# Kernel optimization log

Measured on AMD Instinct MI355X. Metric: run time of the kernel, lower is better.

## Reference

```python
"""One inference step of a hybrid causal decoder trunk (DEPTH layers) for two request groups sharing one set of weights.

Layer pattern (pre-RMSNorm, plain residual adds, SwiGLU channel mixer after every token mixer, final RMSNorm):
  even layers: one combined input projection split into
      A = Conformer convolution module (GLU -> causal depthwise conv width 31 -> LayerNorm over channels -> swish), 512 ch
      B = stick-breaking attention (8 heads x 64, no softmax, no positions, strictly causal, per-head logit bias)
    outputs concatenated -> one output projection.
  odd layers: one combined input projection split into
      C = short gated convolution  B * conv3(C * x), 512 ch
      D = multi-scale causal pooling (4 groups, trailing windows 2/4/8/16, mean minus self, per-group linear, per-channel scale)
    outputs concatenated -> one output projection.

Inputs:
  x_prompt        (BATCH, SEQ, D_MODEL)        positions 0..SEQ-1
  x_sample        (DEC_BATCH, DEC_SEQ, D_MODEL) positions PAST_LEN..PAST_LEN+DEC_SEQ-1
  cache_k/cache_v (N_EVEN, N_POOL, PAGE_SIZE, SB_HEADS, SB_HEAD_DIM)  paged stick-breaking K/V
  state_conformer (N_EVEN, DEC_BATCH, CONV_WIDTH-1, CONV_DIM)   last GLU rows (conv input)
  state_shortconv (N_ODD, DEC_BATCH, SC_WIDTH-1, SC_DIM)        last C*x rows (conv input)
  state_pool      (N_ODD, DEC_BATCH, POOL_MAX-1, POOL_DIM)      last pooling-input rows
  page_table      (DEC_BATCH, N_PAGES) int32
  weights (see setup_inputs)

Returns tuple:
  y_prompt (BATCH, SEQ, D_MODEL), y_sample (DEC_BATCH, DEC_SEQ, D_MODEL),
  k_prompt, v_prompt (N_EVEN, BATCH, SEQ, SB_HEADS, SB_HEAD_DIM),
  k_sample, v_sample (N_EVEN, DEC_BATCH, DEC_SEQ, SB_HEADS, SB_HEAD_DIM),
  conformer_prompt (N_EVEN, BATCH, CONV_WIDTH-1, CONV_DIM), conformer_sample (N_EVEN, DEC_BATCH, CONV_WIDTH-1, CONV_DIM),
  shortconv_prompt (N_ODD, BATCH, SC_WIDTH-1, SC_DIM), shortconv_sample (N_ODD, DEC_BATCH, SC_WIDTH-1, SC_DIM),
  pool_prompt (N_ODD, BATCH, POOL_MAX-1, POOL_DIM), pool_sample (N_ODD, DEC_BATCH, POOL_MAX-1, POOL_DIM)
"""
import jax, jax.numpy as jnp
from jax import lax

D_MODEL = 1024
BATCH = 8
SEQ = 2048
DEPTH = 2
DEC_BATCH = 128
DEC_SEQ = 8
PAST_LEN = 2048
PAGE_SIZE = 128

CONV_DIM = D_MODEL // 2
CONV_WIDTH = 31
SB_HEADS = 8
SB_HEAD_DIM = 64
SB_DIM = SB_HEADS * SB_HEAD_DIM
SB_BIAS_INIT = -6.0
Q_BLOCK = 128
SC_DIM = D_MODEL // 2
SC_WIDTH = 3
POOL_DIM = D_MODEL // 2
POOL_WINDOWS = (2, 4, 8, 16)
POOL_GROUP = POOL_DIM // len(POOL_WINDOWS)
POOL_MAX = max(POOL_WINDOWS)
FFN_DIM = ((-(-8 * D_MODEL // 3) + 255) // 256) * 256
N_EVEN = (DEPTH + 1) // 2
N_ODD = DEPTH // 2
EPS = 1e-6


def rms_norm(x, g):
    xf = x.astype(jnp.float32)
    y = xf * lax.rsqrt(jnp.mean(xf * xf, axis=-1, keepdims=True) + EPS)
    return (y * g.astype(jnp.float32)).astype(x.dtype)


def layer_norm(x, g, b):
    xf = x.astype(jnp.float32)
    mu = jnp.mean(xf, axis=-1, keepdims=True)
    var = jnp.mean(jnp.square(xf - mu), axis=-1, keepdims=True)
    y = (xf - mu) * lax.rsqrt(var + EPS) * g.astype(jnp.float32) + b.astype(jnp.float32)
    return y.astype(x.dtype)


def causal_depthwise_conv(ext, w):
    c = ext.shape[-1]
    return lax.conv_general_dilated(ext, w[:, None, :].astype(ext.dtype), window_strides=(1,), padding='VALID',
                                    dimension_numbers=('NWC', 'WIO', 'NWC'), feature_group_count=c)


def stick_breaking_attention(q, k, v, bias, q_pos, k_pos):
    n, lq, h, dh = q.shape
    qb = min(Q_BLOCK, lq)
    nb = lq // qb
    scale = dh ** -0.5
    qs = q.reshape(n, nb, qb, h, dh).transpose(1, 0, 2, 3, 4)
    ps = q_pos.reshape(nb, qb)
    bias_f = bias.astype(jnp.float32)[None, :, None, None]

    def block(args):
        qblk, pblk = args
        z = jnp.einsum('nqhd,nkhd->nhqk', qblk, k, preferred_element_type=jnp.float32) * scale + bias_f
        mask = k_pos[None, :] < pblk[:, None]
        log_1m = jnp.where(mask, jax.nn.log_sigmoid(-z), 0.0)
        after = lax.cumsum(log_1m, axis=3, reverse=True) - log_1m
        logw = jnp.where(mask, jax.nn.log_sigmoid(z) + after, -jnp.inf)
        wgt = jnp.exp(logw)
        return jnp.einsum('nhqk,nkhd->nqhd', wgt.astype(v.dtype), v)

    out = lax.map(block, (qs, ps))
    return out.transpose(1, 0, 2, 3, 4).reshape(n, lq, h * dh)


def conformer_sb_mixer(hn, conv_prev, k_past, v_past, start, w_in, conv_w, conv_b, ln_g, ln_b, sb_bias, w_out):
    n, L, _ = hn.shape
    proj = hn @ w_in
    a_val, a_gate, q, k, v = jnp.split(
        proj, [CONV_DIM, 2 * CONV_DIM, 2 * CONV_DIM + SB_DIM, 2 * CONV_DIM + 2 * SB_DIM], axis=-1)
    glu = a_val * jax.nn.sigmoid(a_gate)
    ext = jnp.concatenate([conv_prev, glu], axis=1)
    a = causal_depthwise_conv(ext, conv_w) + conv_b
    a = jax.nn.silu(layer_norm(a, ln_g, ln_b))
    new_conv = ext[:, -(CONV_WIDTH - 1):]
    q = q.reshape(n, L, SB_HEADS, SB_HEAD_DIM)
    k = k.reshape(n, L, SB_HEADS, SB_HEAD_DIM)
    v = v.reshape(n, L, SB_HEADS, SB_HEAD_DIM)
    k_all = jnp.concatenate([k_past, k], axis=1)
    v_all = jnp.concatenate([v_past, v], axis=1)
    q_pos = start + jnp.arange(L, dtype=jnp.int32)
    k_pos = jnp.arange(k_all.shape[1], dtype=jnp.int32)
    b = stick_breaking_attention(q, k_all, v_all, sb_bias, q_pos, k_pos)
    out = jnp.concatenate([a, b], axis=-1) @ w_out
    return out, new_conv, k, v


def shortconv_pool_mixer(hn, sc_prev, pool_prev, start, w_in, sc_w, pool_w, pool_scale, w_out):
    n, L, _ = hn.shape
    proj = hn @ w_in
    gb, gc, xv, u = jnp.split(proj, [SC_DIM, 2 * SC_DIM, 3 * SC_DIM], axis=-1)
    ext = jnp.concatenate([sc_prev, gc * xv], axis=1)
    c = gb * causal_depthwise_conv(ext, sc_w)
    new_sc = ext[:, -(SC_WIDTH - 1):]
    p = POOL_MAX - 1
    pext = jnp.concatenate([pool_prev, u], axis=1)
    cs = jnp.pad(jnp.cumsum(pext.astype(jnp.float32), axis=1), ((0, 0), (1, 0), (0, 0)))
    pos = start + jnp.arange(L, dtype=jnp.int32)
    groups = []
    for gi, w in enumerate(POOL_WINDOWS):
        lo, hi = gi * POOL_GROUP, (gi + 1) * POOL_GROUP
        wsum = cs[:, p + 1:p + 1 + L, lo:hi] - cs[:, p + 1 - w:p + 1 - w + L, lo:hi]
        cnt = jnp.minimum(w, pos + 1).astype(jnp.float32)[None, :, None]
        groups.append(wsum / cnt)
    pooled = jnp.concatenate(groups, axis=-1).astype(u.dtype) - u
    pooled = pooled.reshape(n, L, len(POOL_WINDOWS), POOL_GROUP)
    d = jnp.einsum('nlgc,gcd->nlgd', pooled, pool_w).reshape(n, L, POOL_DIM) * pool_scale
    new_pool = pext[:, -p:]
    out = jnp.concatenate([c, d], axis=-1) @ w_out
    return out, new_sc, new_pool


def swiglu(h, w_in, w_out):
    g, u = jnp.split(h @ w_in, 2, axis=-1)
    return (jax.nn.silu(g) * u) @ w_out


def setup_inputs(seed: int = 0) -> dict:
    key = jax.random.key(seed)
    ks = jax.random.split(key, 32)
    n_pages = PAST_LEN // PAGE_SIZE
    n_pool = (5 * DEC_BATCH * n_pages + 3) // 4
    f32 = jnp.float32
    nrm = lambda k, shape, s: (jax.random.normal(k, shape, f32) * s).astype(f32)
    perm = jax.random.permutation(ks[7], n_pool)
    page_table = perm[:DEC_BATCH * n_pages].reshape(DEC_BATCH, n_pages).astype(jnp.int32)
    e_in = 2 * CONV_DIM + 3 * SB_DIM
    o_in = 3 * SC_DIM + POOL_DIM
    return {
        "x_prompt": nrm(ks[0], (BATCH, SEQ, D_MODEL), 1.0),
        "x_sample": nrm(ks[1], (DEC_BATCH, DEC_SEQ, D_MODEL), 1.0),
        "cache_k": nrm(ks[2], (N_EVEN, n_pool, PAGE_SIZE, SB_HEADS, SB_HEAD_DIM), 1.0),
        "cache_v": nrm(ks[3], (N_EVEN, n_pool, PAGE_SIZE, SB_HEADS, SB_HEAD_DIM), 1.0),
        "state_conformer": nrm(ks[4], (N_EVEN, DEC_BATCH, CONV_WIDTH - 1, CONV_DIM), 0.5),
        "state_shortconv": nrm(ks[5], (N_ODD, DEC_BATCH, SC_WIDTH - 1, SC_DIM), 1.0),
        "state_pool": nrm(ks[6], (N_ODD, DEC_BATCH, POOL_MAX - 1, POOL_DIM), 1.0),
        "page_table": page_table,
        "norm_mix_g": 1.0 + nrm(ks[8], (DEPTH, D_MODEL), 0.02),
        "norm_ffn_g": 1.0 + nrm(ks[9], (DEPTH, D_MODEL), 0.02),
        "norm_final_g": 1.0 + nrm(ks[10], (D_MODEL,), 0.02),
        "w_in_even": nrm(ks[11], (N_EVEN, D_MODEL, e_in), D_MODEL ** -0.5),
        "conv_a_w": nrm(ks[12], (N_EVEN, CONV_WIDTH, CONV_DIM), CONV_WIDTH ** -0.5),
        "conv_a_b": nrm(ks[13], (N_EVEN, CONV_DIM), 0.01),
        "ln_a_g": 1.0 + nrm(ks[14], (N_EVEN, CONV_DIM), 0.02),
        "ln_a_b": nrm(ks[15], (N_EVEN, CONV_DIM), 0.01),
        "sb_bias": SB_BIAS_INIT + nrm(ks[24], (N_EVEN, SB_HEADS), 0.5),
        "w_out_even": nrm(ks[16], (N_EVEN, CONV_DIM + SB_DIM, D_MODEL), (CONV_DIM + SB_DIM) ** -0.5),
        "w_in_odd": nrm(ks[17], (N_ODD, D_MODEL, o_in), D_MODEL ** -0.5),
        "conv_c_w": nrm(ks[18], (N_ODD, SC_WIDTH, SC_DIM), SC_WIDTH ** -0.5),
        "pool_w": nrm(ks[19], (N_ODD, len(POOL_WINDOWS), POOL_GROUP, POOL_GROUP), POOL_GROUP ** -0.5),
        "pool_scale": 1.0 + nrm(ks[20], (N_ODD, POOL_DIM), 0.1),
        "w_out_odd": nrm(ks[21], (N_ODD, SC_DIM + POOL_DIM, D_MODEL), (SC_DIM + POOL_DIM) ** -0.5),
        "w_ffn_in": nrm(ks[22], (DEPTH, D_MODEL, 2 * FFN_DIM), D_MODEL ** -0.5),
        "w_ffn_out": nrm(ks[23], (DEPTH, FFN_DIM, D_MODEL), FFN_DIM ** -0.5),
    }


def reference(x_prompt, x_sample, cache_k, cache_v, state_conformer, state_shortconv, state_pool, page_table,
              norm_mix_g, norm_ffn_g, norm_final_g, w_in_even, conv_a_w, conv_a_b, ln_a_g, ln_a_b, sb_bias,
              w_out_even, w_in_odd, conv_c_w, pool_w, pool_scale, w_out_odd, w_ffn_in, w_ffn_out):

    def trunk(x, start, conv_prev, k_past, v_past, sc_prev, pool_prev):
        h = x
        new_conv, new_k, new_v, new_sc, new_pool = [], [], [], [], []
        for layer in range(DEPTH):
            i = layer // 2
            hn = rms_norm(h, norm_mix_g[layer])
            if layer % 2 == 0:
                mix, c_new, k_new, v_new = conformer_sb_mixer(
                    hn, conv_prev(i), k_past(i), v_past(i), start, w_in_even[i], conv_a_w[i], conv_a_b[i],
                    ln_a_g[i], ln_a_b[i], sb_bias[i], w_out_even[i])
                new_conv.append(c_new)
                new_k.append(k_new)
                new_v.append(v_new)
            else:
                mix, s_new, p_new = shortconv_pool_mixer(
                    hn, sc_prev(i), pool_prev(i), start, w_in_odd[i], conv_c_w[i], pool_w[i], pool_scale[i],
                    w_out_odd[i])
                new_sc.append(s_new)
                new_pool.append(p_new)
            h = h + mix
            h = h + swiglu(rms_norm(h, norm_ffn_g[layer]), w_ffn_in[layer], w_ffn_out[layer])
        y = rms_norm(h, norm_final_g)
        return (y, jnp.stack(new_k), jnp.stack(new_v), jnp.stack(new_conv), jnp.stack(new_sc), jnp.stack(new_pool))

    bp, dt = x_prompt.shape[0], x_prompt.dtype
    y_p, k_p, v_p, conv_p, sc_p, pool_p = trunk(
        x_prompt, 0,
        lambda i: jnp.zeros((bp, CONV_WIDTH - 1, CONV_DIM), dt),
        lambda i: jnp.zeros((bp, 0, SB_HEADS, SB_HEAD_DIM), dt),
        lambda i: jnp.zeros((bp, 0, SB_HEADS, SB_HEAD_DIM), dt),
        lambda i: jnp.zeros((bp, SC_WIDTH - 1, SC_DIM), dt),
        lambda i: jnp.zeros((bp, POOL_MAX - 1, POOL_DIM), dt))

    bs = x_sample.shape[0]
    past_len = page_table.shape[1] * cache_k.shape[2]
    gather = lambda cache, i: cache[i][page_table].reshape(bs, past_len, SB_HEADS, SB_HEAD_DIM)
    y_s, k_s, v_s, conv_s, sc_s, pool_s = trunk(
        x_sample, past_len,
        lambda i: state_conformer[i],
        lambda i: gather(cache_k, i),
        lambda i: gather(cache_v, i),
        lambda i: state_shortconv[i],
        lambda i: state_pool[i])

    return (y_p, y_s, k_p, v_p, k_s, v_s, conv_p, conv_s, sc_p, sc_s, pool_p, pool_s)
```

## Files before the change

### kernel.hip

```cpp
#include <hip/hip_runtime.h>
#include <cstdio>
#include <cstdint>

namespace pg8 {
#define PG8_LAS __attribute__((address_space(3)))
typedef unsigned short bf16_t;
typedef short bf16x8 __attribute__((ext_vector_type(8)));
typedef float f32x4 __attribute__((ext_vector_type(4)));
typedef unsigned u32x4 __attribute__((ext_vector_type(4)));
constexpr int BM = 256, BK = 64, HALF = 128, HTB = HALF * BK * 2  , STAGE_BYTES = 8 * HTB, NXCD = 8, WGM = 8;

__host__ __device__ __forceinline__ int lds_byte(int r, int c) { const int st = (r >> 4) * 2 + (c >> 5), rr = r & 15, cc = c & 31, ob = rr * 64 + cc * 2; return st * 1024 + (ob ^ (((ob >> 9) & 1) << 5)); }
__host__ __device__ __forceinline__ void stage_rc(int b, int& R, int& C) { const int st = b / 1024, sb = b % 1024, swz = sb ^ (((sb >> 9) & 1) << 5); R = (st >> 1) * 16 + swz / 64; C = (st & 1) * 32 + (swz % 64) / 2; }
__host__ __device__ __forceinline__ int perm32(int rho) { const int n = rho >> 4, i = rho & 15; return 8 * (i >> 2) + 4 * n + (i & 3); }

struct Unit { int pm, pn, i; };
struct Gemm { const bf16_t* A; const bf16_t* Bt; int M, N, K; };

struct StaticOrder {
    int nM, nN, nwg, G, c;
    __host__ __device__ void init(int M, int N, int G_, int c_) { nM = M / BM; nN = N / BM; nwg = nM * nN; G = G_; c = c_; }
    __host__ __device__ bool next(int i, Unit& u) const {
        const long L = (long)i * G + c; if (L >= nwg) return false;
        int wgid = (int)L; { const int q = nwg / NXCD, r = nwg % NXCD, xcd = wgid % NXCD, off = wgid / NXCD; wgid = (xcd < r ? xcd * (q + 1) : r * (q + 1) + (xcd - r) * q) + off; }
        const int nig = WGM * nN, gid = wgid / nig, fm = gid * WGM, gsz = (nM - fm) < WGM ? (nM - fm) : WGM;
        u.pm = fm + ((wgid % nig) % gsz); u.pn = (wgid % nig) / gsz; u.i = i; return true;
    }
    __device__ __forceinline__ void a_ready(const Unit&) const {}
    __device__ __forceinline__ void done(const Unit&) const {}
};

__device__ __forceinline__ unsigned cvt_pk_bf16(float lo, float hi) { unsigned r; asm volatile("v_cvt_pk_bf16_f32 %0, %1, %2" : "=v"(r) : "v"(lo), "v"(hi)); return r; }
typedef float f32x2 __attribute__((ext_vector_type(2)));
typedef unsigned u32x4e __attribute__((ext_vector_type(4)));
constexpr int NROWS_P = 16384;
constexpr float RMS_EPS = 1e-6f;
constexpr size_t XMiB = 1u << 20, XWS_STATS = 50 * XMiB, XWS_XN = 52 * XMiB, XWS_GLU = 86 * XMiB, XWS_Q = 103 * XMiB, XWS_K = 120 * XMiB, XWS_V = 137 * XMiB, XWS_AB = 154 * XMiB, XWS_ACT = 188 * XMiB, XWS_LO = 282 * XMiB;
constexpr size_t XO_KP = (size_t)17408 * 1024, XO_VP = XO_KP + (size_t)16384 * 512, XO_KS = XO_VP + (size_t)16384 * 512, XO_VS = XO_KS + (size_t)1024 * 512;
constexpr float XQSCALE = 0.125f * 1.4426950408889634f;
constexpr int RS_OFF = 131072, RS_SLOTS = 8;
template <class Sched> __device__ __forceinline__ void prefetch_rowscale(PG8_LAS unsigned char* lds, const float* stats, const Sched& S, int tid, int wid) {
    PG8_LAS float* T = (PG8_LAS float*)(lds + RS_OFF);
    const int r = tid & 255, sh = wid >> 2;
    f32x4 v[4][4]; bool ok[4];
#pragma unroll
    for (int j = 0; j < 4; ++j) { Unit u{0, 0, 0}; ok[j] = S.next(2 * j + sh, u); const int pm = ok[j] ? u.pm : 0;
        const f32x4* p = (const f32x4*)(stats + (size_t)(pm * BM + r) * 16);
        v[j][0] = p[0]; v[j][1] = p[1]; v[j][2] = p[2]; v[j][3] = p[3]; }
#pragma unroll
    for (int j = 0; j < 4; ++j) { const f32x4 a = v[j][0], b = v[j][1], c = v[j][2], d = v[j][3];
        const float s = ((a[0] + a[1]) + (a[2] + a[3])) + ((b[0] + b[1]) + (b[2] + b[3])) + ((c[0] + c[1]) + (c[2] + c[3])) + ((d[0] + d[1]) + (d[2] + d[3]));
        if (ok[j]) T[(2 * j + sh) * 256 + r] = 1.0f / sqrtf(s * (1.0f / 1024.0f) + RMS_EPS); }
    __syncthreads();
}
__device__ __forceinline__ void load_rowscale(float (&rs)[2][4], PG8_LAS const unsigned char* lds, const Unit& u, int wr, int fr) {
    const PG8_LAS float* T = (const PG8_LAS float*)(lds + RS_OFF) + (u.i & (RS_SLOTS - 1)) * 256;
#pragma unroll
    for (int ai = 0; ai < 2; ++ai)
#pragma unroll
        for (int m = 0; m < 4; ++m) rs[ai][m] = T[ai * HALF + wr * 64 + m * 16 + fr];
}
__device__ __forceinline__ float sigmoidf_(float x) { return __builtin_amdgcn_rcpf(1.0f + __builtin_amdgcn_exp2f(-1.4426950408889634f * x)); }
__device__ __forceinline__ f32x4 sigmoid4(const f32x4 x) { const f32x4 t = x * -1.4426950408889634f; const f32x4 e = {__builtin_amdgcn_exp2f(t[0]), __builtin_amdgcn_exp2f(t[1]), __builtin_amdgcn_exp2f(t[2]), __builtin_amdgcn_exp2f(t[3])};
    const f32x4 d = e + 1.0f; return (f32x4){__builtin_amdgcn_rcpf(d[0]), __builtin_amdgcn_rcpf(d[1]), __builtin_amdgcn_rcpf(d[2]), __builtin_amdgcn_rcpf(d[3])}; }
__device__ __forceinline__ u32x4e pack8(const f32x4 a, const f32x4 b) { u32x4e w; w.x = cvt_pk_bf16(a[0], a[1]); w.y = cvt_pk_bf16(a[2], a[3]); w.z = cvt_pk_bf16(b[0], b[1]); w.w = cvt_pk_bf16(b[2], b[3]); return w; }

struct EpiInEven {
    static constexpr bool PERM = true, AFTER_DRAIN = false, INIT_ACC = false, ROWSCALE = true;
    unsigned char* ws; float* out; PG8_LAS unsigned char* lds;
    __device__ __forceinline__ void operator()(const f32x4 (&acc)[2][2][4][2], const Unit& u, int wr, int wc, int fr, int fq) const {
        const float* stats = (const float*)(ws + XWS_STATS); bf16_t* GLU = (bf16_t*)(ws + XWS_GLU); bf16_t* Q = (bf16_t*)(ws + XWS_Q); bf16_t* Kb = (bf16_t*)(ws + XWS_K); bf16_t* Vb = (bf16_t*)(ws + XWS_V);
        float* kp = out + XO_KP; float* vp = out + XO_VP; float* ks = out + XO_KS; float* vs = out + XO_VS; const float qscale = XQSCALE;
        float rs[2][4]; load_rowscale(rs, lds, u, wr, fr);
        const int pn = u.pn;
        if (pn < 4) {
#pragma unroll
            for (int ai = 0; ai < 2; ++ai)
#pragma unroll
                for (int m = 0; m < 4; ++m) { const int row = u.pm * BM + ai * HALF + wr * 64 + m * 16 + fr; const float r = rs[ai][m];
                    f32x4 o[2];
#pragma unroll
                    for (int n = 0; n < 2; ++n) { const f32x4 val = acc[ai][0][m][n] * r, gate = acc[ai][1][m][n] * r; o[n] = val * sigmoid4(gate); }
                    *(u32x4e*)(GLU + (size_t)row * 512 + pn * 128 + wc * 32 + 8 * fq) = pack8(o[0], o[1]); }
        } else {
            const int t = (pn - 4) >> 1, colt = ((pn - 4) & 1) * 256;
#pragma unroll
            for (int ai = 0; ai < 2; ++ai)
#pragma unroll
                for (int m = 0; m < 4; ++m) { const int row = u.pm * BM + ai * HALF + wr * 64 + m * 16 + fr; const float r = rs[ai][m];
#pragma unroll
                    for (int bj = 0; bj < 2; ++bj) { const int col = colt + bj * HALF + wc * 32 + 8 * fq;
                        f32x4 v0 = acc[ai][bj][m][0] * r, v1 = acc[ai][bj][m][1] * r;
                        if (t == 0) { v0 = v0 * qscale; v1 = v1 * qscale; *(u32x4e*)(Q + (size_t)row * 512 + col) = pack8(v0, v1); }
                        else { float* fo; bf16_t* bo;
                            if (t == 1) { fo = row < NROWS_P ? kp + (size_t)row * 512 : ks + (size_t)(row - NROWS_P) * 512; bo = Kb; }
                            else        { fo = row < NROWS_P ? vp + (size_t)row * 512 : vs + (size_t)(row - NROWS_P) * 512; bo = Vb; }
                            *(f32x4*)(fo + col) = v0; *(f32x4*)(fo + col + 4) = v1; *(u32x4e*)(bo + (size_t)row * 512 + col) = pack8(v0, v1); } } }
        }
    }
};
struct EpiInOdd {
    static constexpr bool PERM = true, AFTER_DRAIN = false, INIT_ACC = false, ROWSCALE = true;
    unsigned char* ws; PG8_LAS unsigned char* lds;
    __device__ __forceinline__ void operator()(const f32x4 (&acc)[2][2][4][2], const Unit& u, int wr, int wc, int fr, int fq) const {
        const float* stats = (const float*)(ws + XWS_STATS); bf16_t* GB = (bf16_t*)(ws + XWS_GLU); bf16_t* CX = (bf16_t*)(ws + XWS_Q); bf16_t* U = (bf16_t*)(ws + XWS_K);
        float rs[2][4]; load_rowscale(rs, lds, u, wr, fr);
        const int pn = u.pn;
        if (pn >= 2 && pn < 6) {
#pragma unroll
            for (int ai = 0; ai < 2; ++ai)
#pragma unroll
                for (int m = 0; m < 4; ++m) { const int row = u.pm * BM + ai * HALF + wr * 64 + m * 16 + fr; const float r2 = rs[ai][m] * rs[ai][m];
                    const f32x4 o0 = acc[ai][0][m][0] * acc[ai][1][m][0] * r2, o1 = acc[ai][0][m][1] * acc[ai][1][m][1] * r2;
                    *(u32x4e*)(CX + (size_t)row * 512 + (pn - 2) * 128 + wc * 32 + 8 * fq) = pack8(o0, o1); }
        } else {
            bf16_t* O = pn < 2 ? GB : U; const int colt = (pn & 1) * 256;
#pragma unroll
            for (int ai = 0; ai < 2; ++ai)
#pragma unroll
                for (int m = 0; m < 4; ++m) { const int row = u.pm * BM + ai * HALF + wr * 64 + m * 16 + fr; const float r = rs[ai][m];
#pragma unroll
                    for (int bj = 0; bj < 2; ++bj) *(u32x4e*)(O + (size_t)row * 512 + colt + bj * HALF + wc * 32 + 8 * fq) = pack8(acc[ai][bj][m][0] * r, acc[ai][bj][m][1] * r); }
        }
    }
};
struct EpiFfn {
    static constexpr bool PERM = true, AFTER_DRAIN = false, INIT_ACC = false, ROWSCALE = true;
    unsigned char* ws; PG8_LAS unsigned char* lds;
    __device__ __forceinline__ void operator()(const f32x4 (&acc)[2][2][4][2], const Unit& u, int wr, int wc, int fr, int fq) const {
        const float* stats = (const float*)(ws + XWS_STATS); bf16_t* ACT = (bf16_t*)(ws + XWS_ACT);
        float rs[2][4]; load_rowscale(rs, lds, u, wr, fr);
#pragma unroll
        for (int ai = 0; ai < 2; ++ai)
#pragma unroll
            for (int m = 0; m < 4; ++m) { const int row = u.pm * BM + ai * HALF + wr * 64 + m * 16 + fr; const float r = rs[ai][m];
                f32x4 o[2];
#pragma unroll
                for (int n = 0; n < 2; ++n) { const f32x4 g = acc[ai][0][m][n] * r, uu = acc[ai][1][m][n] * r; o[n] = g * sigmoid4(g) * uu; }
                *(u32x4e*)(ACT + (size_t)row * 2816 + u.pn * 128 + wc * 32 + 8 * fq) = pack8(o[0], o[1]); }
    }
};
__device__ __forceinline__ float bf_lo_(unsigned w) { return __builtin_bit_cast(float, w << 16); }
__device__ __forceinline__ float bf_hi_(unsigned w) { return __builtin_bit_cast(float, w & 0xffff0000u); }
__device__ __forceinline__ void split8(const f32x4 x0, const f32x4 x1, u32x4e& hi, u32x4e& lo) {
    hi = pack8(x0, x1);
    const f32x4 r0 = {x0[0] - bf_lo_(hi.x), x0[1] - bf_hi_(hi.x), x0[2] - bf_lo_(hi.y), x0[3] - bf_hi_(hi.y)}, r1 = {x1[0] - bf_lo_(hi.z), x1[1] - bf_hi_(hi.z), x1[2] - bf_lo_(hi.w), x1[3] - bf_hi_(hi.w)};
    lo = pack8(r0, r1);
}
__device__ __forceinline__ void join8(const u32x4e hi, const u32x4e lo, f32x4& x0, f32x4& x1) {
    x0 = (f32x4){bf_lo_(hi.x) + bf_lo_(lo.x), bf_hi_(hi.x) + bf_hi_(lo.x), bf_lo_(hi.y) + bf_lo_(lo.y), bf_hi_(hi.y) + bf_hi_(lo.y)};
    x1 = (f32x4){bf_lo_(hi.z) + bf_lo_(lo.z), bf_hi_(hi.z) + bf_hi_(lo.z), bf_lo_(hi.w) + bf_lo_(lo.w), bf_hi_(hi.w) + bf_hi_(lo.w)};
}
template <bool BASE_F32, bool RLO = true, bool WLO = true> struct EpiRes {
    static constexpr bool PERM = true, AFTER_DRAIN = false, INIT_ACC = true, ROWSCALE = false;
    unsigned char* ws; const float* base_p; const float* base_s;
    __device__ __forceinline__ void init(f32x4 (&acc)[2][2][4][2], const Unit& u, int wr, int wc, int fr, int fq) const {
        const int col0 = u.pn * BM + wc * 32 + 8 * fq;
        const bf16_t* HI = (const bf16_t*)(ws + XWS_XN); const bf16_t* LO = (const bf16_t*)(ws + XWS_LO);
#pragma unroll
        for (int ai = 0; ai < 2; ++ai)
#pragma unroll
            for (int m = 0; m < 4; ++m) { const int row = u.pm * BM + ai * HALF + wr * 64 + m * 16 + fr;
                if constexpr (BASE_F32) { const float* b = row < NROWS_P ? base_p + (size_t)row * 1024 : base_s + (size_t)(row - NROWS_P) * 1024;
#pragma unroll
                    for (int bj = 0; bj < 2; ++bj) { acc[ai][bj][m][0] = __builtin_nontemporal_load((const f32x4*)(b + col0 + bj * HALF)); acc[ai][bj][m][1] = __builtin_nontemporal_load((const f32x4*)(b + col0 + bj * HALF + 4)); }
                } else {
#pragma unroll
                    for (int bj = 0; bj < 2; ++bj) { const size_t o = (size_t)row * 1024 + col0 + bj * HALF;
                        if constexpr (RLO) join8(*(const u32x4e*)(HI + o), *(const u32x4e*)(LO + o), acc[ai][bj][m][0], acc[ai][bj][m][1]);
                        else { const u32x4e hi = *(const u32x4e*)(HI + o); acc[ai][bj][m][0] = (f32x4){bf_lo_(hi.x), bf_hi_(hi.x), bf_lo_(hi.y), bf_hi_(hi.y)}; acc[ai][bj][m][1] = (f32x4){bf_lo_(hi.z), bf_hi_(hi.z), bf_lo_(hi.w), bf_hi_(hi.w)}; } } } }
    }
    __device__ __forceinline__ void operator()(const f32x4 (&acc)[2][2][4][2], const Unit& u, int wr, int wc, int fr, int fq) const {
        bf16_t* HI = (bf16_t*)(ws + XWS_XN); bf16_t* LO = (bf16_t*)(ws + XWS_LO); float* stats = (float*)(ws + XWS_STATS);
        const int col0 = u.pn * BM + wc * 32 + 8 * fq;
#pragma unroll
        for (int ai = 0; ai < 2; ++ai)
#pragma unroll
            for (int m = 0; m < 4; ++m) { const int row = u.pm * BM + ai * HALF + wr * 64 + m * 16 + fr; float ss = 0.f;
#pragma unroll
                for (int bj = 0; bj < 2; ++bj) { const size_t o = (size_t)row * 1024 + col0 + bj * HALF;
                    const f32x4 x0 = acc[ai][bj][m][0], x1 = acc[ai][bj][m][1];
                    ss += (x0[0] * x0[0] + x0[1] * x0[1]) + (x0[2] * x0[2] + x0[3] * x0[3]) + (x1[0] * x1[0] + x1[1] * x1[1]) + (x1[2] * x1[2] + x1[3] * x1[3]);
                    if constexpr (WLO) { u32x4e hi, lo; split8(x0, x1, hi, lo); *(u32x4e*)(HI + o) = hi; *(u32x4e*)(LO + o) = lo; } else *(u32x4e*)(HI + o) = pack8(x0, x1); }
                ss += __shfl_xor(ss, 16); ss += __shfl_xor(ss, 32);
                if (fq == 0) stats[(size_t)row * 16 + 4 * u.pn + wc] = ss; }
    }
};
using EpiRes0 = EpiRes<true, false, false>; using EpiResM = EpiRes<false, false, false>; using EpiResL = EpiRes<false, false, true>;

template <class Epi, class Sched, bool ALIGN_EPI = false, bool SP2 = false>
__device__ __forceinline__ void gemm_phase(PG8_LAS unsigned char* lds, const Gemm g, const Sched& S, const Epi& E, const int wid) {
    int lane_v; asm volatile("v_mbcnt_lo_u32_b32 %0, -1, 0\n\tv_mbcnt_hi_u32_b32 %0, -1, %0" : "=v"(lane_v)); const int lane = lane_v, tid = wid * 64 + lane, wr = wid >> 2, wc = wid & 3, fr = lane & 15, fq = lane >> 4;
    const int K = g.K, nt = K / BK;
    unsigned voffA[2], voffB[2];
#pragma unroll
    for (int i = 0; i < 2; ++i) { int R, C; stage_rc(tid * 16 + i * 8192, R, C); const int Rb = Epi::PERM ? ((R & ~31) + perm32(R & 31)) : R;
        voffA[i] = (unsigned)(R * K + C) * 2u; voffB[i] = (unsigned)(Rb * K + C) * 2u; }
    const size_t kstep = (size_t)(BK * 2);
    const size_t hstep = (size_t)HALF * K * 2;
    const size_t tstep = 2 * hstep;
    const unsigned ldsw = (unsigned)wid * 1024u;
    const int aoff = lds_byte(wr * 64 + fr, fq * 8), boff = lds_byte(wc * 32 + fr, fq * 8);
#define PG8_SA(b, h) (((b) * 2 + (h)) * HTB)
#define PG8_SB(b, h) ((4 + (b) * 2 + (h)) * HTB)
#define PG8_STAGE(bufoff, gbase, voff) do { _Pragma("unroll") for (int _i = 0; _i < 2; ++_i) \
        __builtin_amdgcn_global_load_lds((const unsigned*)((const char*)(gbase) + (voff)[_i]), (PG8_LAS unsigned*)(lds + (bufoff) + ldsw + _i * 8192), 16, 0, 0); } while (0)
#define PG8_LDA(dst, b, h) do { _Pragma("unroll") for (int m = 0; m < 4; ++m) _Pragma("unroll") for (int k = 0; k < 2; ++k) dst[m][k] = *(const PG8_LAS bf16x8*)(lds + PG8_SA(b, h) + aoff + m * 2048 + k * 1024); } while (0)
#define PG8_LDB(dst, b, h) do { _Pragma("unroll") for (int n = 0; n < 2; ++n) _Pragma("unroll") for (int k = 0; k < 2; ++k) dst[n][k] = *(const PG8_LAS bf16x8*)(lds + PG8_SB(b, h) + boff + n * 2048 + k * 1024); } while (0)
#define PG8_MMA(ai, bj, At, Bt) do { __builtin_amdgcn_s_setprio(1); _Pragma("unroll") for (int m = 0; m < 4; ++m) _Pragma("unroll") for (int n = 0; n < 2; ++n) _Pragma("unroll") for (int k = 0; k < 2; ++k) \
        acc[ai][bj][m][n] = __builtin_amdgcn_mfma_f32_16x16x32_bf16(Bt[n][k], At[m][k], acc[ai][bj][m][n], 0, 0, 0); __builtin_amdgcn_s_setprio(0); } while (0)
#define PG8_WAIT_V(n) asm volatile("s_waitcnt vmcnt(" #n ")" ::: "memory")
#define PG8_WAIT_L(n) asm volatile("s_waitcnt lgkmcnt(" #n ")" ::: "memory")
#define PG8_BAR __builtin_amdgcn_s_barrier()
#define PG8_SCHED __builtin_amdgcn_sched_barrier(0)
    Unit cur, nxt; int ui = 0;
    if (!S.next(0, cur)) return;
    f32x4 acc[2][2][4][2];
#pragma unroll
    for (int a = 0; a < 2; ++a)
#pragma unroll
        for (int b = 0; b < 2; ++b)
#pragma unroll
            for (int m = 0; m < 4; ++m)
#pragma unroll
                for (int n = 0; n < 2; ++n) acc[a][b][m][n] = (f32x4){0.f, 0.f, 0.f, 0.f};
    if constexpr (Epi::INIT_ACC) E.init(acc, cur, wr, wc, fr, fq);
    bf16x8 At[4][2], B0[2][2], B1[2][2];
    const char* cA = (const char*)g.A + (size_t)cur.pm * tstep; const char* cB = (const char*)g.Bt + (size_t)cur.pn * tstep;
    S.a_ready(cur);
    if constexpr (SP2) {
        PG8_STAGE(PG8_SB(0, 0), cB, voffB); PG8_STAGE(PG8_SB(0, 1), cB + hstep, voffB); PG8_STAGE(PG8_SA(0, 0), cA, voffA); PG8_STAGE(PG8_SA(0, 1), cA + hstep, voffA);
        if (wr == 1) PG8_BAR;
        PG8_WAIT_V(2); PG8_BAR;
        PG8_STAGE(PG8_SB(1, 0), cB + kstep, voffB); PG8_STAGE(PG8_SA(1, 0), cA + kstep, voffA); PG8_STAGE(PG8_SB(1, 1), cB + hstep + kstep, voffB);
        PG8_WAIT_V(6); PG8_BAR;
    } else {
        PG8_STAGE(PG8_SB(0, 0), cB, voffB); PG8_STAGE(PG8_SA(0, 0), cA, voffA); PG8_STAGE(PG8_SB(0, 1), cB + hstep, voffB); PG8_STAGE(PG8_SA(0, 1), cA + hstep, voffA);
        if (wr == 1) PG8_BAR;
        PG8_WAIT_V(4); PG8_BAR;
        PG8_STAGE(PG8_SB(1, 0), cB + kstep, voffB); PG8_STAGE(PG8_SA(1, 0), cA + kstep, voffA); PG8_STAGE(PG8_SB(1, 1), cB + hstep + kstep, voffB);
        PG8_WAIT_V(6); PG8_BAR;
    }
    for (;;) {
        const bool has_next = S.next(ui + 1, nxt);
        const char* nA = has_next ? (const char*)g.A + (size_t)nxt.pm * tstep : cA; const char* nB = has_next ? (const char*)g.Bt + (size_t)nxt.pn * tstep : cB;
        for (int t = 0; t < nt; t += 2) {
            const bool last = (t == nt - 2);
            const char* a1 = cA + (size_t)(t + 1) * kstep;
            const char* a2 = last ? nA : cA + (size_t)(t + 2) * kstep; const char* b2 = last ? nB : cB + (size_t)(t + 2) * kstep;
            const char* a3 = a2 + kstep; const char* b3 = b2 + kstep;
            if (last && has_next) S.a_ready(nxt);
            if constexpr (SP2) {
            PG8_LDB(B0, 0, 0); PG8_LDB(B1, 0, 1); PG8_SCHED; PG8_LDA(At, 0, 0); PG8_STAGE(PG8_SA(1, 1), a1 + hstep, voffA);
            PG8_WAIT_V(8); PG8_WAIT_L(0); PG8_BAR; PG8_MMA(0, 0, At, B0); PG8_MMA(0, 1, At, B1); PG8_BAR; PG8_SCHED;
            PG8_LDA(At, 0, 1); PG8_STAGE(PG8_SB(0, 0), b2, voffB); PG8_STAGE(PG8_SB(0, 1), b2 + hstep, voffB); PG8_STAGE(PG8_SA(0, 0), a2, voffA);
            PG8_WAIT_V(8); PG8_WAIT_L(0); PG8_BAR; PG8_MMA(1, 0, At, B0); PG8_MMA(1, 1, At, B1); PG8_BAR; PG8_SCHED;
            PG8_LDB(B0, 1, 0); PG8_LDB(B1, 1, 1); PG8_SCHED; PG8_LDA(At, 1, 0); PG8_STAGE(PG8_SA(0, 1), a2 + hstep, voffA);
            PG8_WAIT_V(8); PG8_WAIT_L(0); PG8_BAR; PG8_MMA(0, 0, At, B0); PG8_MMA(0, 1, At, B1); PG8_BAR; PG8_SCHED;
            PG8_LDA(At, 1, 1); PG8_STAGE(PG8_SB(1, 0), b3, voffB); PG8_STAGE(PG8_SB(1, 1), b3 + hstep, voffB); PG8_STAGE(PG8_SA(1, 0), a3, voffA);
            PG8_WAIT_V(8); PG8_WAIT_L(0); PG8_BAR; PG8_MMA(1, 0, At, B0); PG8_MMA(1, 1, At, B1); PG8_BAR; PG8_SCHED;
            } else {
            PG8_LDB(B0, 0, 0); PG8_SCHED; PG8_LDA(At, 0, 0); PG8_STAGE(PG8_SA(1, 1), a1 + hstep, voffA);
            PG8_WAIT_L(8); PG8_BAR; PG8_WAIT_L(0); PG8_MMA(0, 0, At, B0); PG8_BAR; PG8_SCHED;
            PG8_LDB(B1, 0, 1); PG8_STAGE(PG8_SB(0, 0), b2, voffB);
            PG8_BAR; PG8_WAIT_L(0); PG8_MMA(0, 1, At, B1); PG8_BAR;
            PG8_LDA(At, 0, 1); PG8_STAGE(PG8_SA(0, 0), a2, voffA);
            PG8_BAR; PG8_WAIT_L(0); PG8_MMA(1, 0, At, B0); PG8_BAR; PG8_SCHED;
            PG8_STAGE(PG8_SB(0, 1), b2 + hstep, voffB);
            PG8_WAIT_V(6); PG8_BAR; PG8_MMA(1, 1, At, B1); PG8_BAR;
            PG8_LDB(B0, 1, 0); PG8_SCHED; PG8_LDA(At, 1, 0); PG8_STAGE(PG8_SA(0, 1), a2 + hstep, voffA);
            PG8_WAIT_L(8); PG8_BAR; PG8_WAIT_L(0); PG8_MMA(0, 0, At, B0); PG8_BAR; PG8_SCHED;
            PG8_LDB(B1, 1, 1); PG8_STAGE(PG8_SB(1, 0), b3, voffB);
            PG8_BAR; PG8_WAIT_L(0); PG8_MMA(0, 1, At, B1); PG8_BAR;
            PG8_LDA(At, 1, 1); PG8_STAGE(PG8_SA(1, 0), a3, voffA);
            PG8_BAR; PG8_WAIT_L(0); PG8_MMA(1, 0, At, B0); PG8_BAR; PG8_SCHED;
            PG8_STAGE(PG8_SB(1, 1), b3 + hstep, voffB);
            PG8_WAIT_V(6); PG8_BAR; PG8_MMA(1, 1, At, B1); PG8_BAR;
            }
        }
        if constexpr (ALIGN_EPI) { if (wr == 0) PG8_BAR; }
        if constexpr (!Epi::AFTER_DRAIN) { E(acc, cur, wr, wc, fr, fq); S.done(cur); }
        if (!has_next) break;
#pragma unroll
        for (int a = 0; a < 2; ++a)
#pragma unroll
            for (int b = 0; b < 2; ++b)
#pragma unroll
                for (int m = 0; m < 4; ++m)
#pragma unroll
                    for (int n = 0; n < 2; ++n) acc[a][b][m][n] = (f32x4){0.f, 0.f, 0.f, 0.f};
        if constexpr (Epi::INIT_ACC) E.init(acc, nxt, wr, wc, fr, fq);
        cur = nxt; cA = nA; cB = nB; ++ui;
        if constexpr (ALIGN_EPI) { if (wr == 1) PG8_BAR; }
    }
    PG8_WAIT_V(0);
    if constexpr (!ALIGN_EPI) { if (wr == 0) PG8_BAR; }
    PG8_BAR;
    if constexpr (Epi::AFTER_DRAIN) { E.fused(acc, cur, wr, wc, fr, fq, lds, wid, lane); S.done(cur); }
#undef PG8_SA
#undef PG8_SB
#undef PG8_STAGE
#undef PG8_LDA
#undef PG8_LDB
#undef PG8_MMA
#undef PG8_WAIT_V
#undef PG8_WAIT_L
#undef PG8_BAR
#undef PG8_SCHED
}
}
constexpr int NWAVES = 8;
constexpr int DM = 1024, MP = 16384, MS = 1024, MT = MP + MS;
constexpr int SEQ = 2048, DSEQ = 8, NB = 8, NDB = 128, PAST = 2048, PAGE = 128, NPAGES = 16;
constexpr int CD_ = 512, CW = 31, NH = 8, HD = 64, FFN = 2816;
constexpr int N_IN_E = 2560, N_IN_O = 2048, N_FF = 2 * FFN;
constexpr float EPS = 1e-6f;
constexpr float LOG2E = 1.4426950408889634f;
constexpr float QSCALE = 0.125f * LOG2E;

constexpr size_t O_Y = 0, O_KP = (size_t)MT * DM, O_VP = O_KP + (size_t)MP * 512, O_KS = O_VP + (size_t)MP * 512, O_VS = O_KS + (size_t)MS * 512;
constexpr size_t O_CONVP = O_VS + (size_t)MS * 512, O_CONVS = O_CONVP + (size_t)NB * 30 * 512, O_SCP = O_CONVS + (size_t)NDB * 30 * 512, O_SCS = O_SCP + (size_t)NB * 2 * 512;
constexpr size_t O_POOLP = O_SCS + (size_t)NDB * 2 * 512, O_POOLS = O_POOLP + (size_t)NB * 15 * 512, O_END = O_POOLS + (size_t)NDB * 15 * 512;
static_assert(O_END == 38924288, "d_out map");

constexpr size_t MiB = 1u << 20;
constexpr size_t WS_CTL = 0, CTL_ZERO_BYTES = 64 * 1024;
constexpr size_t WS_WE_IN = 2 * MiB, WS_WE_OUT = 7 * MiB, WS_WO_IN = 9 * MiB, WS_WO_OUT = 13 * MiB, WS_WF_IN = 15 * MiB  , WS_WF_OUT = 37 * MiB  ;
constexpr size_t WS_POOLWT = 49 * MiB, WS_STATS = 50 * MiB, WS_XN = 52 * MiB, WS_GLU = 86 * MiB, WS_Q = 103 * MiB, WS_K = 120 * MiB, WS_V = 137 * MiB, WS_AB = 154 * MiB, WS_ACT = 188 * MiB, WS_LO = 282 * MiB, WS_END = 316 * MiB;
constexpr size_t WS_GB = WS_GLU, WS_CX = WS_Q, WS_U = WS_K, WS_CDD = WS_AB;
static_assert(WS_LO == pg8::XWS_LO && WS_LO + (size_t)MT * DM * 2 <= WS_END && WS_STATS == pg8::XWS_STATS && WS_XN == pg8::XWS_XN && WS_GLU == pg8::XWS_GLU && WS_Q == pg8::XWS_Q && WS_K == pg8::XWS_K && WS_V == pg8::XWS_V && WS_AB == pg8::XWS_AB && WS_ACT == pg8::XWS_ACT && O_KP == pg8::XO_KP && O_VS == pg8::XO_VS, "maps");
static_assert(WS_XN + (size_t)MT * DM * 2 <= WS_GLU && WS_GLU + (size_t)MT * 512 * 2 <= WS_Q && WS_AB + (size_t)MT * DM * 2 <= WS_ACT && WS_ACT + (size_t)MT * FFN * 2 <= WS_LO, "d_ws map");
constexpr int CW_BAR = 4096;
static_assert((CW_BAR + 3456) * 4 <= (int)CTL_ZERO_BYTES, "barrier words inside the zeroed region");

constexpr int RING_OFF = 0, RING_BYTES = 139264;
constexpr int LDSCTL_OFF = RING_BYTES, MISC_OFF = LDSCTL_OFF + 320;
constexpr int LDS_BYTES = 147456;
static_assert(MISC_OFF + 128 <= LDS_BYTES, "LDS map");

#define GAS __attribute__((address_space(1)))
#define LAS __attribute__((address_space(3)))
typedef unsigned short bf16;
typedef unsigned v4u __attribute__((ext_vector_type(4)));
typedef unsigned v2u __attribute__((ext_vector_type(2)));
typedef float f32x4 __attribute__((ext_vector_type(4)));
typedef float f32x2 __attribute__((ext_vector_type(2)));
typedef GAS unsigned gu32;
#define RLX_AGENT __ATOMIC_RELAXED, __HIP_MEMORY_SCOPE_AGENT
#define LDS_WAIT() asm volatile("s_waitcnt lgkmcnt(0)" ::: "memory")
#define VM_WAIT() asm volatile("s_waitcnt vmcnt(0)" ::: "memory")
__device__ __forceinline__ unsigned f2bf(float f) { unsigned u = __builtin_bit_cast(unsigned, f); return (u + 0x7fffu + ((u >> 16) & 1u)) >> 16; }
__device__ __forceinline__ unsigned pk2(float lo, float hi) { return f2bf(lo) | (f2bf(hi) << 16); }
__device__ __forceinline__ float bf2f(unsigned b) { return __builtin_bit_cast(float, b << 16); }
__device__ __forceinline__ float bflo(unsigned w) { return __builtin_bit_cast(float, w << 16); }
__device__ __forceinline__ float bfhi(unsigned w) { return __builtin_bit_cast(float, w & 0xffff0000u); }
__device__ __forceinline__ float ex2(float x) { return __builtin_amdgcn_exp2f(x); }
__device__ __forceinline__ float lg2(float x) { return __builtin_amdgcn_logf(x); }
__device__ __forceinline__ float sigm(float x) { return __builtin_amdgcn_rcpf(1.0f + ex2(-LOG2E * x)); }

#define XB_TMO      128
#define XB_XCNT(j)  (256  + 64 * (j))
#define XB_XSUB(j)  (1280 + 64 * (j))
#define XB_XGEN(j)  (2304 + 64 * (j))
#define XB_TOP      3328
#define XB_TOPGEN   3392
#define XCD_BAR_WORDS 3456
#define XB_SPIN_CAP (1u << 18)

__device__ __forceinline__ unsigned xb_ld(unsigned* p)              { return __hip_atomic_load(p, __ATOMIC_RELAXED, __HIP_MEMORY_SCOPE_AGENT); }
__device__ __forceinline__ unsigned xb_add(unsigned* p, unsigned v) { return __hip_atomic_fetch_add(p, v, __ATOMIC_RELAXED, __HIP_MEMORY_SCOPE_AGENT); }
__device__ __forceinline__ unsigned xb_xcc_id() { return (unsigned)__builtin_amdgcn_s_getreg((3 << 11) | 20) & 0xFu; }
#define XB_SPIN(cond, bar) do { unsigned _sp = 0; while (cond) { __builtin_amdgcn_s_sleep(1); \
    if ((++_sp & 255u) == 0u) { if (xb_ld(&(bar)[XB_TMO])) break; if (_sp > XB_SPIN_CAP) { atomicAdd(&(bar)[XB_TMO], 1u); break; } } } } while (0)

struct XcdBarrier {
    unsigned* bar; unsigned x; int wv;
    volatile LAS unsigned* st;
};

__device__ __forceinline__ bool xb_thread0(int wv) { unsigned l; asm volatile("v_mbcnt_lo_u32_b32 %0, -1, 0\n\tv_mbcnt_hi_u32_b32 %0, -1, %0" : "=v"(l)); return wv == 0 && l == 0u; }
__device__ __forceinline__ XcdBarrier xcd_barrier_post(unsigned* bar, volatile LAS unsigned* st, int wv) {
    XcdBarrier b; b.bar = bar; b.x = xb_xcc_id(); b.st = st; b.wv = wv;
    if (xb_thread0(wv)) (void)xb_add(&bar[XB_XCNT(b.x)], 1u);
    return b;
}
__device__ __forceinline__ void xcd_barrier_complete(unsigned* bar, unsigned x, unsigned& nloc, unsigned& nx) {
    const unsigned G = gridDim.x * gridDim.y * gridDim.z;
    unsigned sum, cnt, mine, sp = 0u;
    for (;;) {
        sum = 0u; cnt = 0u; mine = 0u;
#pragma unroll
        for (unsigned j = 0; j < 16; ++j) { const unsigned c = xb_ld(&bar[XB_XCNT(j)]); sum += c; cnt += (c > 0u) ? 1u : 0u; mine = (j == x) ? c : mine; }
        if (sum == G) break;
        __builtin_amdgcn_s_sleep(1);
        if ((++sp & 255u) == 0u) { if (xb_ld(&bar[XB_TMO])) break; if (sp > XB_SPIN_CAP) { atomicAdd(&bar[XB_TMO], 1u); break; } }
    }
    nloc = mine > 0u ? mine : 1u; nx = cnt > 0u ? cnt : 1u;
}

__device__ __forceinline__ void xcd_barrier(const XcdBarrier& b) {
    asm volatile("s_waitcnt vmcnt(0)" ::: "memory");
    __syncthreads();
    if (xb_thread0(b.wv)) {
        unsigned* bar = b.bar;
        __builtin_amdgcn_s_waitcnt(0);
        unsigned nloc = b.st[0], nx = b.st[1];
        if (nloc == 0u) { xcd_barrier_complete(bar, b.x, nloc, nx); b.st[0] = nloc; b.st[1] = nx; }
        const unsigned old = xb_add(&bar[XB_XSUB(b.x)], 1u);
        const unsigned gen = old / nloc;
        if (old + 1u == (gen + 1u) * nloc) {
            __builtin_amdgcn_fence(__ATOMIC_RELEASE, "agent");
            asm volatile("s_waitcnt vmcnt(0)" ::: "memory");
            const unsigned og = xb_add(&bar[XB_TOP], 1u);
            const unsigned tg = og / nx;
            if (og + 1u == (tg + 1u) * nx) xb_add(&bar[XB_TOPGEN], 1u);
            else XB_SPIN(xb_ld(&bar[XB_TOPGEN]) == tg, bar);
            __builtin_amdgcn_fence(__ATOMIC_ACQUIRE, "agent");
            xb_add(&bar[XB_XGEN(b.x)], 1u);
            asm volatile("s_waitcnt vmcnt(0)" ::: "memory");
        } else {
            XB_SPIN(xb_ld(&bar[XB_XGEN(b.x)]) == gen, bar);
            __builtin_amdgcn_fence(__ATOMIC_ACQUIRE, "agent");
            asm volatile("s_waitcnt vmcnt(0)" ::: "memory");
        }
    }
    __syncthreads();
}
namespace sba {
using bf16x8 = __attribute__((ext_vector_type(8))) short;
using s16x4 = __attribute__((ext_vector_type(4))) short;
using f32x16 = __attribute__((ext_vector_type(16))) float;
using u32x4 = __attribute__((ext_vector_type(4))) unsigned;
constexpr int NSLOT = 3, SLOTB = 8192, L_K = 0, L_V = NSLOT * SLOTB, L_OST = 2 * NSLOT * SLOTB, L_BYTES = L_OST + 8 * 4096;
constexpr int PQ = 512, PO = 1024;
__device__ __forceinline__ int crow(int r, int hi) { return (r & 3) + 8 * (r >> 2) + 4 * hi; }
__device__ __forceinline__ void glds16(const void* gbase  , unsigned voff  , unsigned lds_dst) { unsigned keep;
    asm volatile("s_mov_b32 %0, m0\n\ts_mov_b32 m0, %3\n\ts_nop 0\n\tglobal_load_lds_dwordx4 %1, %2\n\ts_mov_b32 m0, %0" : "=&s"(keep) : "v"(voff), "s"(gbase), "s"(lds_dst) : "memory"); }
__device__ __forceinline__ int fresh_lane() { int l; asm volatile("v_mbcnt_lo_u32_b32 %0, -1, 0\n\tv_mbcnt_hi_u32_b32 %0, -1, %0" : "=v"(l)); return l; }
typedef float f32x2_t __attribute__((ext_vector_type(2))); typedef __bf16 bf16x2_t __attribute__((ext_vector_type(2)));
__device__ __forceinline__ unsigned cvtpk(float lo, float hi) { f32x2_t v = {lo, hi}; bf16x2_t b = __builtin_convertvector(v, bf16x2_t); return __builtin_bit_cast(unsigned, b); }
#define SBA_WAIT_BAR(N) asm volatile("s_waitcnt vmcnt(" #N ") lgkmcnt(0)\n\ts_barrier" ::: "memory")
typedef __attribute__((address_space(3))) const char* lcp;
__device__ __forceinline__ void qkt(f32x16& p0, f32x16& p1, lcp Kslot, const bf16x8* qr, const f32x16& cin, int r32, int hi) {
    lcp kb = Kslot + hi * 1024 + r32 * 16;
#pragma unroll
    for (int d0 = 0; d0 < 4; ++d0) {
        const bf16x8 b0 = *(const __attribute__((address_space(3))) bf16x8*)(kb + d0 * 2048);
        const bf16x8 b1 = *(const __attribute__((address_space(3))) bf16x8*)(kb + d0 * 2048 + 512);
        if (d0 == 0) { p0 = __builtin_amdgcn_mfma_f32_32x32x16_bf16(b0, qr[0], cin, 0, 0, 0); p1 = __builtin_amdgcn_mfma_f32_32x32x16_bf16(b1, qr[0], cin, 0, 0, 0); }
        else { p0 = __builtin_amdgcn_mfma_f32_32x32x16_bf16(b0, qr[d0], p0, 0, 0, 0); p1 = __builtin_amdgcn_mfma_f32_32x32x16_bf16(b1, qr[d0], p1, 0, 0, 0); } }
}
__device__ __forceinline__ void pv(f32x16* o, int vb, bf16x8 pa0, bf16x8 pa1, bf16x8 pa2, bf16x8 pa3) {
#pragma unroll
    for (int d0 = 0; d0 < 2; ++d0) { s16x4 lo[4], hi[4];
#pragma unroll
        for (int ks = 0; ks < 4; ++ks) {
            asm volatile("ds_read_b64_tr_b16 %0,%1 offset:%c2" : "=&v"(lo[ks]) : "v"(vb), "i"(d0 * 4096 + ks * 1024) : "memory");
            asm volatile("ds_read_b64_tr_b16 %0,%1 offset:%c2" : "=&v"(hi[ks]) : "v"(vb), "i"(d0 * 4096 + ks * 1024 + 512) : "memory"); }
        asm volatile("s_waitcnt lgkmcnt(0)" ::: "memory"); __builtin_amdgcn_sched_barrier(0);
#define SBA_PK(k) (bf16x8){lo[k][0], lo[k][1], lo[k][2], lo[k][3], hi[k][0], hi[k][1], hi[k][2], hi[k][3]}
        o[d0] = __builtin_amdgcn_mfma_f32_32x32x16_bf16(pa0, SBA_PK(0), o[d0], 0, 0, 0);
        o[d0] = __builtin_amdgcn_mfma_f32_32x32x16_bf16(pa1, SBA_PK(1), o[d0], 0, 0, 0);
        o[d0] = __builtin_amdgcn_mfma_f32_32x32x16_bf16(pa2, SBA_PK(2), o[d0], 0, 0, 0);
        o[d0] = __builtin_amdgcn_mfma_f32_32x32x16_bf16(pa3, SBA_PK(3), o[d0], 0, 0, 0);
#undef SBA_PK
    }
}
__device__ __forceinline__ float sp2(float z) { return fmaxf(z, 0.f) + __builtin_amdgcn_logf(1.0f + __builtin_amdgcn_exp2f(-__builtin_fabsf(z))); }
template <bool BAND> __device__ __forceinline__ void sb_tile(f32x16& p0, f32x16& p1, float& A, u32x4 (&pw)[4], int kv0, int qabs, int hi, float hsel) {
    float s0[16], s1[16];
#pragma unroll
    for (int r = 0; r < 16; ++r) { s0[r] = sp2(p0[r]); s1[r] = sp2(p1[r]);
        if (BAND) { const int kv = kv0 + crow(r, hi); if (kv >= qabs) s0[r] = 0.f; if (kv + 32 >= qabs) s1[r] = 0.f; } }
    float glo[8], ghi[8];
#pragma unroll
    for (int g = 0; g < 4; ++g) {
        const float a = (s0[4 * g] + s0[4 * g + 1]) + (s0[4 * g + 2] + s0[4 * g + 3]), b = (s1[4 * g] + s1[4 * g + 1]) + (s1[4 * g + 2] + s1[4 * g + 3]);
        auto ra = __builtin_amdgcn_permlane32_swap(__float_as_uint(a), __float_as_uint(a), false, false);
        auto rb = __builtin_amdgcn_permlane32_swap(__float_as_uint(b), __float_as_uint(b), false, false);
        glo[g] = __uint_as_float(ra[0]); ghi[g] = __uint_as_float(ra[1]); glo[4 + g] = __uint_as_float(rb[0]); ghi[4 + g] = __uint_as_float(rb[1]); }
    float run = A;
#pragma unroll
    for (int G = 7; G >= 0; --G) {
        float c = run + hsel * ghi[G];
        if (G < 4) {
#pragma unroll
            for (int i = 3; i >= 0; --i) { c += s0[4 * G + i]; const float w = __builtin_amdgcn_exp2f(p0[4 * G + i] - c); p0[4 * G + i] = w; }
        } else {
#pragma unroll
            for (int i = 3; i >= 0; --i) { c += s1[4 * (G - 4) + i]; const float w = __builtin_amdgcn_exp2f(p1[4 * (G - 4) + i] - c); p1[4 * (G - 4) + i] = w; }
        }
        run += glo[G] + ghi[G];
    }
    A = run;
    if (BAND) {
#pragma unroll
        for (int r = 0; r < 16; ++r) { const int kv = kv0 + crow(r, hi); if (kv >= qabs) p0[r] = 0.f; if (kv + 32 >= qabs) p1[r] = 0.f; }
    }
#pragma unroll
    for (int k = 0; k < 2; ++k) {
        pw[k] = (u32x4){cvtpk(p0[8 * k], p0[8 * k + 1]), cvtpk(p0[8 * k + 2], p0[8 * k + 3]), cvtpk(p0[8 * k + 4], p0[8 * k + 5]), cvtpk(p0[8 * k + 6], p0[8 * k + 7])};
        pw[2 + k] = (u32x4){cvtpk(p1[8 * k], p1[8 * k + 1]), cvtpk(p1[8 * k + 2], p1[8 * k + 3]), cvtpk(p1[8 * k + 4], p1[8 * k + 5]), cvtpk(p1[8 * k + 6], p1[8 * k + 7])}; }
}
__device__ __forceinline__ void bar4(__attribute__((address_space(3))) unsigned* cnt, unsigned& target, int lane) {
    target += 4u;
    if (lane == 0) __hip_atomic_fetch_add((unsigned*)cnt, 1u, __ATOMIC_RELAXED, __HIP_MEMORY_SCOPE_WORKGROUP);
    for (unsigned sp = 0; *(volatile __attribute__((address_space(3))) unsigned*)cnt < target && sp < (1u << 22); ++sp) __builtin_amdgcn_s_sleep(1);
    asm volatile("" ::: "memory");
}
constexpr int L_BAR4 = L_OST + 8 * 4096;
template <int NW> __device__ __forceinline__ void unitT(int b, int h, int qb, const unsigned short* Q, const unsigned short* K, const unsigned short* V, unsigned short* O, float bias2,
                                     __attribute__((address_space(3))) unsigned char* shm, int wid, unsigned& btarget) {
    constexpr int QB = 32 * NW, PCS = 8 / NW;
    const int lane = fresh_lane(); const int r32 = lane & 31, hi = lane >> 5;
    const long rowbase = (long)b * 2048; const int q0 = qb * QB;
    const unsigned short* Qw = Q + (rowbase + q0 + wid * 32) * PQ + h * 64;
    const unsigned short* Kh = K + rowbase * PQ + h * 64; const unsigned short* Vh = V + rowbase * PQ + h * 64;
    const unsigned lds0 = (unsigned)(uintptr_t)shm;
    __attribute__((address_space(3))) unsigned* bcnt = (__attribute__((address_space(3))) unsigned*)(shm + L_BAR4);
    const unsigned koffL = (unsigned)(lane * PQ) * 2u, voffL = (unsigned)((lane >> 2) * PQ + (lane & 3) * 8) * 2u;
#define SBA_DMA(t, slot) do { _Pragma("unroll") for (int pc_ = 0; pc_ < PCS; ++pc_) { const int pc = wid + NW * pc_; \
        glds16(Kh + (long)(t) * 64 * PQ + pc * 8, koffL, (unsigned)__builtin_amdgcn_readfirstlane(lds0 + L_K + pc * 1024 + (slot))); \
        glds16(Vh + (long)(t) * 64 * PQ + (long)(16 * (pc & 3)) * PQ + (pc >> 2) * 32, voffL, (unsigned)__builtin_amdgcn_readfirstlane(lds0 + L_V + pc * 1024 + (slot))); } } while (0)
#define SBA_SYNC() do { if constexpr (NW == 8) { asm volatile("s_barrier" ::: "memory"); } else { bar4(bcnt, btarget, lane); } } while (0)
    const int vb0 = (int)(lds0 + L_V) + ((lane >> 4) & 1) * 32 + (lane & 3) * 8 + (4 * hi + ((lane & 15) >> 2)) * 64;
    const lcp shm3 = (lcp)shm;
    const int NT = (q0 + QB) / 64;
    bf16x8 qr[4];
#pragma unroll
    for (int d0 = 0; d0 < 4; ++d0) qr[d0] = *reinterpret_cast<const bf16x8*>(&Qw[(long)r32 * PQ + d0 * 16 + hi * 8]);
    SBA_DMA(NT - 1, 0); SBA_DMA(NT - 2, SLOTB);
    float A = 0.f; f32x16 o[2]; o[0] = f32x16{}; o[1] = f32x16{};
    f32x16 cin;
#pragma unroll
    for (int r = 0; r < 16; ++r) cin[r] = bias2;
    const int qabs = q0 + wid * 32 + r32, qmin = q0 + wid * 32;
    const float hsel = hi == 0 ? 1.f : 0.f;
    int slot = 0, slot2 = 2 * SLOTB;
    for (int i = 0; i < NT; ++i) {
        const int t = NT - 1 - i;
        if (i + 1 < NT) { if constexpr (NW == 8) asm volatile("s_waitcnt vmcnt(2) lgkmcnt(0)" ::: "memory"); else asm volatile("s_waitcnt vmcnt(4) lgkmcnt(0)" ::: "memory"); }
        else asm volatile("s_waitcnt vmcnt(0) lgkmcnt(0)" ::: "memory");
        SBA_SYNC();
        if (i + 2 < NT) SBA_DMA(t - 2, slot2);
        const int kv0 = 64 * t;
        if (kv0 < qmin + 31) {
            f32x16 p0, p1; u32x4 pw[4];
            qkt(p0, p1, shm3 + L_K + slot, qr, cin, r32, hi);
            if (kv0 + 63 >= qmin) sb_tile<true>(p0, p1, A, pw, kv0, qabs, hi, hsel); else sb_tile<false>(p0, p1, A, pw, kv0, qabs, hi, hsel);
            pv(o, vb0 + slot, __builtin_bit_cast(bf16x8, pw[0]), __builtin_bit_cast(bf16x8, pw[1]), __builtin_bit_cast(bf16x8, pw[2]), __builtin_bit_cast(bf16x8, pw[3]));
        }
        slot = slot == 2 * SLOTB ? 0 : slot + SLOTB; slot2 = slot2 == 2 * SLOTB ? 0 : slot2 + SLOTB;
    }
    unsigned short* Ow = O + (rowbase + q0 + wid * 32) * PO + h * 64;
    { const int lane = fresh_lane(); const int r32 = lane & 31, hi = lane >> 5; __attribute__((address_space(3))) unsigned short* stg = (__attribute__((address_space(3))) unsigned short*)(shm + L_OST) + wid * 2048;
#pragma unroll
        for (int r = 0; r < 16; ++r) { const int orow = crow(r, hi);
#pragma unroll
            for (int d0 = 0; d0 < 2; ++d0) stg[orow * 64 + d0 * 32 + r32] = (unsigned short)(cvtpk(o[d0][r], 0.f) & 0xffffu); }
        asm volatile("s_waitcnt lgkmcnt(0)" ::: "memory");
#pragma unroll
        for (int i = 0; i < 4; ++i) { const int row = i * 8 + (lane >> 3), ch = lane & 7; const u32x4 v = *(const __attribute__((address_space(3))) u32x4*)(stg + row * 64 + ch * 8); *(u32x4*)(Ow + (long)row * PO + ch * 8) = v; } }
    asm volatile("s_waitcnt lgkmcnt(0)" ::: "memory");
    SBA_SYNC();
#undef SBA_DMA
#undef SBA_SYNC
}
constexpr int P4_RK = 4, P4_RV = 5, P4_LV = P4_RK * SLOTB, P4_BAR = (P4_RK + P4_RV) * SLOTB, P4_BYTES = P4_BAR + 256;
__device__ __forceinline__ void unitP4(int b, int h, int qb, const unsigned short* Q, const unsigned short* K, const unsigned short* V, unsigned short* O, float bias2,
                                       __attribute__((address_space(3))) unsigned char* shm, int wid, unsigned& btarget) {
    const int lane = fresh_lane(); const int r32 = lane & 31, hi = lane >> 5;
    const long rowbase = (long)b * 2048; const int q0 = qb * 128;
    const unsigned short* Qw = Q + (rowbase + q0 + wid * 32) * PQ + h * 64;
    const unsigned short* Kh = K + rowbase * PQ + h * 64; const unsigned short* Vh = V + rowbase * PQ + h * 64;
    const unsigned lds0 = (unsigned)(uintptr_t)shm;
    __attribute__((address_space(3))) unsigned* bcnt = (__attribute__((address_space(3))) unsigned*)(shm + P4_BAR);
    const int NT = (q0 + 128) / 64;
#define P4_DMA(j, ks, vs) do { const long t_ = (long)(NT - 1 - (j)); const int ln_ = fresh_lane(); const unsigned koffL = (unsigned)(ln_ * PQ) * 2u, voffL = (unsigned)((ln_ >> 2) * PQ + (ln_ & 3) * 8) * 2u;     _Pragma("unroll") for (int pc_ = 0; pc_ < 2; ++pc_) { const int pc = wid + 4 * pc_; \
        glds16(Kh + t_ * 64 * PQ + pc * 8, koffL, (unsigned)__builtin_amdgcn_readfirstlane(lds0 + pc * 1024 + (ks))); \
        glds16(Vh + t_ * 64 * PQ + (long)(16 * (pc & 3)) * PQ + (pc >> 2) * 32, voffL, (unsigned)__builtin_amdgcn_readfirstlane(lds0 + P4_LV + pc * 1024 + (vs))); } } while (0)
#define P4_WAIT(i) do { if ((i) + 2 < NT) asm volatile("s_waitcnt vmcnt(4) lgkmcnt(0)" ::: "memory"); else asm volatile("s_waitcnt vmcnt(0) lgkmcnt(0)" ::: "memory"); bar4(bcnt, btarget, lane); } while (0)
    const int vb0 = (int)(lds0 + P4_LV) + ((lane >> 4) & 1) * 32 + (lane & 3) * 8 + (4 * hi + ((lane & 15) >> 2)) * 64;
    const lcp shm3 = (lcp)shm;
    bf16x8 qr[4];
#pragma unroll
    for (int d0 = 0; d0 < 4; ++d0) qr[d0] = *reinterpret_cast<const bf16x8*>(&Qw[(long)r32 * PQ + d0 * 16 + hi * 8]);
    P4_DMA(0, 0, 0); P4_DMA(1, SLOTB, SLOTB); if (NT > 2) P4_DMA(2, 2 * SLOTB, 2 * SLOTB);
    float A = 0.f; f32x16 o[2]; o[0] = f32x16{}; o[1] = f32x16{};
    f32x16 cin;
#pragma unroll
    for (int r = 0; r < 16; ++r) cin[r] = bias2;
    const int qabs = q0 + wid * 32 + r32, qmin = q0 + wid * 32;
    const float hsel = hi == 0 ? 1.f : 0.f;
    int ks3 = 3 * SLOTB, vs3 = 3 * SLOTB;
#define P4_ADV() do { ks3 = ks3 == (P4_RK - 1) * SLOTB ? 0 : ks3 + SLOTB; vs3 = vs3 == (P4_RV - 1) * SLOTB ? 0 : vs3 + SLOTB; } while (0)
#pragma nounroll
    for (int i = 0; i < 2; ++i) {
        P4_WAIT(i);
        if (i + 3 < NT) P4_DMA(i + 3, ks3, vs3);
        P4_ADV();
        const int kv0 = 64 * (NT - 1 - i);
        if (kv0 < qmin + 31) {
            f32x16 p0, p1; u32x4 pw[4];
            qkt(p0, p1, shm3 + i * SLOTB, qr, cin, r32, hi);
            if (kv0 + 63 >= qmin) sb_tile<true>(p0, p1, A, pw, kv0, qabs, hi, hsel); else sb_tile<false>(p0, p1, A, pw, kv0, qabs, hi, hsel);
            pv(o, vb0 + i * SLOTB, __builtin_bit_cast(bf16x8, pw[0]), __builtin_bit_cast(bf16x8, pw[1]), __builtin_bit_cast(bf16x8, pw[2]), __builtin_bit_cast(bf16x8, pw[3]));
        }
    }
    if (NT > 2) {
        f32x16 zc0, zc1; u32x4 pw[4];
#pragma unroll
        for (int k = 0; k < 4; ++k) pw[k] = (u32x4){0u, 0u, 0u, 0u};
        qkt(zc0, zc1, shm3 + 2 * SLOTB, qr, cin, r32, hi);
        int kcur = 2 * SLOTB, vcur = 2 * SLOTB, vprev = SLOTB;
#pragma nounroll
        for (int i = 2; i < NT; ++i) {
            P4_WAIT(i);
            if (i + 3 < NT) P4_DMA(i + 3, ks3, vs3);
            P4_ADV();
            const int knext = (i + 1 < NT) ? (kcur == (P4_RK - 1) * SLOTB ? 0 : kcur + SLOTB) : kcur;
            f32x16 zn0, zn1;
            qkt(zn0, zn1, shm3 + knext, qr, cin, r32, hi);
            pv(o, vb0 + vprev, __builtin_bit_cast(bf16x8, pw[0]), __builtin_bit_cast(bf16x8, pw[1]), __builtin_bit_cast(bf16x8, pw[2]), __builtin_bit_cast(bf16x8, pw[3]));
            sb_tile<false>(zc0, zc1, A, pw, 64 * (NT - 1 - i), qabs, hi, hsel);
            zc0 = zn0; zc1 = zn1; vprev = vcur; kcur = knext; vcur = vcur == (P4_RV - 1) * SLOTB ? 0 : vcur + SLOTB;
        }
        pv(o, vb0 + vprev, __builtin_bit_cast(bf16x8, pw[0]), __builtin_bit_cast(bf16x8, pw[1]), __builtin_bit_cast(bf16x8, pw[2]), __builtin_bit_cast(bf16x8, pw[3]));
    }
    asm volatile("s_waitcnt lgkmcnt(0)" ::: "memory");
    bar4(bcnt, btarget, lane);
    unsigned short* Ow = O + (rowbase + q0 + wid * 32) * PO + h * 64;
    { const int lane = fresh_lane(); const int r32 = lane & 31, hi = lane >> 5; __attribute__((address_space(3))) unsigned short* stg = (__attribute__((address_space(3))) unsigned short*)shm + wid * 2048;
#pragma unroll
        for (int r = 0; r < 16; ++r) { const int orow = crow(r, hi);
#pragma unroll
            for (int d0 = 0; d0 < 2; ++d0) stg[orow * 64 + d0 * 32 + r32] = (unsigned short)(cvtpk(o[d0][r], 0.f) & 0xffffu); }
        asm volatile("s_waitcnt lgkmcnt(0)" ::: "memory");
#pragma unroll
        for (int i = 0; i < 4; ++i) { const int row = i * 8 + (lane >> 3), ch = lane & 7; const u32x4 v = *(const __attribute__((address_space(3))) u32x4*)(stg + row * 64 + ch * 8); *(u32x4*)(Ow + (long)row * PO + ch * 8) = v; } }
    asm volatile("s_waitcnt lgkmcnt(0)" ::: "memory");
    bar4(bcnt, btarget, lane);
#undef P4_DMA
#undef P4_WAIT
#undef P4_ADV
}
#undef SBA_WAIT_BAR
}

namespace sbs {
using bf16x8 = __attribute__((ext_vector_type(8))) short;
using s16x4 = __attribute__((ext_vector_type(4))) short;
using f32x4 = __attribute__((ext_vector_type(4))) float;
using u32x2 = __attribute__((ext_vector_type(2))) unsigned;
using u32x4 = __attribute__((ext_vector_type(4))) unsigned;
#define SLAS __attribute__((address_space(3)))
constexpr int ROWB = 144, VT_BYTES = 32 * ROWB  , L_KT = 8 * VT_BYTES, L_COMB = 16 * VT_BYTES  , L_BYTES = L_COMB + 4 * 64 * 16 * 4, L_SOLO_BYTES = L_KT + 4 * VT_BYTES;
struct Regs { f32x4 k[8]; f32x4 v[8]; };
__device__ __forceinline__ unsigned pk(float a, float b) { return sba::cvtpk(a, b); }
__device__ __forceinline__ bf16x8 pack8(const f32x4 a, const f32x4 b) { u32x4 w = {pk(a[0], a[1]), pk(a[2], a[3]), pk(b[0], b[1]), pk(b[2], b[3])}; return __builtin_bit_cast(bf16x8, w); }
__device__ __forceinline__ void load_step(Regs& R, const float* kp, const float* vp, int s, int l15, int fq) {
    const float* kr = kp + (size_t)(32 * s + fq) * 512 + 4 * l15;
    const float* vr = vp + (size_t)(32 * s + fq) * 512 + 4 * l15;
#pragma unroll
    for (int u = 0; u < 8; ++u) R.k[u] = __builtin_nontemporal_load((const f32x4*)(kr + (size_t)u * 4 * 512));
#pragma unroll
    for (int u = 0; u < 8; ++u) R.v[u] = __builtin_nontemporal_load((const f32x4*)(vr + (size_t)u * 4 * 512));
}
__device__ __forceinline__ void sb16(f32x4& z, float& A, int fq, bool v0, bool v1, bool v2, bool v3) {
    float s[4] = {v0 ? sba::sp2(z[0]) : 0.f, v1 ? sba::sp2(z[1]) : 0.f, v2 ? sba::sp2(z[2]) : 0.f, v3 ? sba::sp2(z[3]) : 0.f};
    const float gs = (s[0] + s[1]) + (s[2] + s[3]);
    const auto a16 = __builtin_amdgcn_permlane16_swap(__float_as_uint(gs), __float_as_uint(gs), false, false);
    const auto e32 = __builtin_amdgcn_permlane32_swap(a16[0], a16[0], false, false);
    const auto o32 = __builtin_amdgcn_permlane32_swap(a16[1], a16[1], false, false);
    const float v0_ = __uint_as_float(e32[0]), v1_ = __uint_as_float(o32[0]), v2_ = __uint_as_float(e32[1]), v3_ = __uint_as_float(o32[1]);
    const float s2_ = v2_ + v3_, s1_ = v1_ + s2_;
    const float after = fq == 0 ? s1_ : (fq == 1 ? s2_ : (fq == 2 ? v3_ : 0.f));
    float c = A + after;
    c += s[3]; const float w3 = v3 ? __builtin_amdgcn_exp2f(z[3] - c) : 0.f;
    c += s[2]; const float w2 = v2 ? __builtin_amdgcn_exp2f(z[2] - c) : 0.f;
    c += s[1]; const float w1 = v1 ? __builtin_amdgcn_exp2f(z[1] - c) : 0.f;
    c += s[0]; const float w0 = v0 ? __builtin_amdgcn_exp2f(z[0] - c) : 0.f;
    z = (f32x4){w0, w1, w2, w3};
    A += v0_ + s1_;
}
__device__ __forceinline__ void pv_step(f32x4 (&O)[4], unsigned vt_rd, bf16x8 wb) {
    s16x4 lo[4], hi[4];
#pragma unroll
    for (int md = 0; md < 4; ++md) {
        asm volatile("ds_read_b64_tr_b16 %0,%1 offset:%c2" : "=&v"(lo[md]) : "v"(vt_rd), "i"(md * 32) : "memory");
        asm volatile("ds_read_b64_tr_b16 %0,%1 offset:%c2" : "=&v"(hi[md]) : "v"(vt_rd), "i"(md * 32 + 16 * ROWB) : "memory"); }
    asm volatile("s_waitcnt lgkmcnt(0)" ::: "memory"); __builtin_amdgcn_sched_barrier(0);
#pragma unroll
    for (int md = 0; md < 4; ++md) { const bf16x8 a = (bf16x8){lo[md][0], lo[md][1], lo[md][2], lo[md][3], hi[md][0], hi[md][1], hi[md][2], hi[md][3]};
        O[md] = __builtin_amdgcn_mfma_f32_16x16x32_bf16(a, wb, O[md], 0, 0, 0); }
}
__device__ __forceinline__ void consume_step(const Regs& R, bf16x8 (&kf)[4], SLAS unsigned char* kt, SLAS unsigned char* vt, unsigned vt_wr, unsigned kt_rd) {
#pragma unroll
    for (int u = 0; u < 8; ++u) { const u32x2 w = {pk(R.k[u][0], R.k[u][1]), pk(R.k[u][2], R.k[u][3])}; *(SLAS u32x2*)(kt + vt_wr + u * 4 * ROWB) = w; }
#pragma unroll
    for (int u = 0; u < 8; ++u) { const u32x2 w = {pk(R.v[u][0], R.v[u][1]), pk(R.v[u][2], R.v[u][3])}; *(SLAS u32x2*)(vt + vt_wr + u * 4 * ROWB) = w; }
#pragma unroll
    for (int g = 0; g < 2; ++g)
#pragma unroll
        for (int kk = 0; kk < 2; ++kk) kf[2 * g + kk] = *(const SLAS bf16x8*)(kt + kt_rd + g * 16 * ROWB + kk * 64);
}
__device__ __forceinline__ void math_step(const bf16x8 (&kf)[4], const bf16x8 (&qf)[2], const f32x4 cin, float& A, f32x4 (&O)[4], unsigned vt_rd, int fq) {
    f32x4 z[2];
#pragma unroll
    for (int g = 0; g < 2; ++g) { z[g] = __builtin_amdgcn_mfma_f32_16x16x32_bf16(kf[2 * g], qf[0], cin, 0, 0, 0);
        z[g] = __builtin_amdgcn_mfma_f32_16x16x32_bf16(kf[2 * g + 1], qf[1], z[g], 0, 0, 0); }
    sb16(z[1], A, fq, true, true, true, true);
    sb16(z[0], A, fq, true, true, true, true);
    pv_step(O, vt_rd, pack8(z[0], z[1]));
}
template <bool SOLO> __device__ __forceinline__ void unit(int b, int hg, const unsigned short* Q, const unsigned short* Kn, const unsigned short* Vn, const float* ck, const float* cv, const int* pt, const float* sbias,
                                     unsigned short* AB, SLAS unsigned char* shm, int wid) {
    const int lane = sba::fresh_lane(); const int l15 = lane & 15, fq = lane >> 4;
    const int h = 4 * hg + (wid & 3), half = SOLO ? 0 : (wid >> 2);
    constexpr int NSTEP = SOLO ? 64 : 32;
    const int row0 = 16384 + 8 * b;
    SLAS unsigned char* vt = shm + wid * VT_BYTES; SLAS unsigned char* kt = shm + L_KT + wid * VT_BYTES;
    const unsigned kt_rd = (unsigned)(l15 * ROWB + fq * 16);
    const unsigned vt_wr = (unsigned)(fq * ROWB + l15 * 8);
    const unsigned vt_rd = (unsigned)(uintptr_t)vt + (unsigned)((4 * fq + (l15 >> 2)) * ROWB + (l15 & 3) * 8);
    const float bias2 = sbias[h] * 1.4426950408889634f;
    const f32x4 cin = {bias2, bias2, bias2, bias2};
    bf16x8 qf[2];
#pragma unroll
    for (int kk = 0; kk < 2; ++kk) { u32x4 w = {0u, 0u, 0u, 0u};
        if (l15 < 8) w = *(const u32x4*)(Q + (size_t)(row0 + l15) * 512 + h * 64 + 32 * kk + 8 * fq);
        qf[kk] = __builtin_bit_cast(bf16x8, w); }
    float A = 0.f; f32x4 O[4];
#pragma unroll
    for (int md = 0; md < 4; ++md) O[md] = (f32x4){0.f, 0.f, 0.f, 0.f};
    const int pg_hi = half == 0 ? 15 : 7;
    const int ptv = pt[b * 16 + l15];
#define SBS_PAGE(pg) __builtin_amdgcn_readlane(ptv, (pg))
    Regs Ra, Rb;
    { const int page = SBS_PAGE(pg_hi); load_step(Ra, ck + (size_t)page * 65536 + h * 64, cv + (size_t)page * 65536 + h * 64, 3, l15, fq); }
    if (half == 0) {
        u32x4 ka[2];
#pragma unroll
        for (int kk = 0; kk < 2; ++kk) { ka[kk] = (u32x4){0u, 0u, 0u, 0u};
            if (l15 < 8) ka[kk] = *(const u32x4*)(Kn + (size_t)(row0 + l15) * 512 + h * 64 + 32 * kk + 8 * fq); }
#pragma unroll
        for (int u = 0; u < 8; ++u) { u32x2 w = {0u, 0u}; const int key = 4 * u + fq;
            if (key < 8) w = *(const u32x2*)(Vn + (size_t)(row0 + key) * 512 + h * 64 + 4 * l15);
            *(SLAS u32x2*)(vt + vt_wr + u * 4 * ROWB) = w; }
        f32x4 z = __builtin_amdgcn_mfma_f32_16x16x32_bf16(__builtin_bit_cast(bf16x8, ka[0]), qf[0], cin, 0, 0, 0);
        z = __builtin_amdgcn_mfma_f32_16x16x32_bf16(__builtin_bit_cast(bf16x8, ka[1]), qf[1], z, 0, 0, 0);
        const int k0 = 4 * fq;
        sb16(z, A, fq, k0 < 8 && k0 < l15, k0 + 1 < 8 && k0 + 1 < l15, k0 + 2 < 8 && k0 + 2 < l15, k0 + 3 < 8 && k0 + 3 < l15);
        asm volatile("s_waitcnt lgkmcnt(0)" ::: "memory");
        pv_step(O, vt_rd, pack8(z, (f32x4){0.f, 0.f, 0.f, 0.f}));
    }
    { const int page = SBS_PAGE(pg_hi); load_step(Rb, ck + (size_t)page * 65536 + h * 64, cv + (size_t)page * 65536 + h * 64, 2, l15, fq); }
    bf16x8 kf[4];
#pragma nounroll
    for (int it = 0; it < NSTEP; it += 2) {
        __builtin_amdgcn_sched_barrier(0);
        consume_step(Ra, kf, kt, vt, vt_wr, kt_rd);
        __builtin_amdgcn_sched_barrier(0);
        if (it + 2 < NSTEP) { const int n = it + 2; const int page = SBS_PAGE(pg_hi - (n >> 2)); load_step(Ra, ck + (size_t)page * 65536 + h * 64, cv + (size_t)page * 65536 + h * 64, 3 - (n & 3), l15, fq); }
        __builtin_amdgcn_sched_barrier(0);
        math_step(kf, qf, cin, A, O, vt_rd, fq);
        __builtin_amdgcn_sched_barrier(0);
        consume_step(Rb, kf, kt, vt, vt_wr, kt_rd);
        __builtin_amdgcn_sched_barrier(0);
        if (it + 3 < NSTEP) { const int n = it + 3; const int page = SBS_PAGE(pg_hi - (n >> 2)); load_step(Rb, ck + (size_t)page * 65536 + h * 64, cv + (size_t)page * 65536 + h * 64, 3 - (n & 3), l15, fq); }
        __builtin_amdgcn_sched_barrier(0);
        math_step(kf, qf, cin, A, O, vt_rd, fq);
        __builtin_amdgcn_sched_barrier(0);
    }
    if constexpr (SOLO) {
        if (l15 < 8) {
#pragma unroll
            for (int md = 0; md < 4; ++md) { const u32x2 w = {pk(O[md][0], O[md][1]), pk(O[md][2], O[md][3])};
                *(u32x2*)(AB + (size_t)(row0 + l15) * 1024 + 512 + h * 64 + 16 * md + 4 * fq) = w; } }
        asm volatile("s_waitcnt lgkmcnt(0)" ::: "memory");
    } else {
    SLAS f32x4* cb = (SLAS f32x4*)(shm + L_COMB) + ((wid & 3) * 64 + lane) * 4;
    if (half == 1) {
#pragma unroll
        for (int md = 0; md < 4; ++md) cb[md] = O[md]; }
    asm volatile("s_waitcnt vmcnt(0) lgkmcnt(0)" ::: "memory");
    __syncthreads();
    if (half == 0) {
        const float f = __builtin_amdgcn_exp2f(-A);
        if (l15 < 8) {
#pragma unroll
            for (int md = 0; md < 4; ++md) { const f32x4 o = O[md] + cb[md] * f; const u32x2 w = {pk(o[0], o[1]), pk(o[2], o[3])};
                *(u32x2*)(AB + (size_t)(row0 + l15) * 1024 + 512 + h * 64 + 16 * md + 4 * fq) = w; } }
    }
    asm volatile("s_waitcnt lgkmcnt(0)" ::: "memory");
    __syncthreads();
    }
}
#undef SBS_PAGE
#undef SLAS
}

namespace tg {
using bf16x8 = __attribute__((ext_vector_type(8))) short;
using f32x4 = __attribute__((ext_vector_type(4))) float;
#define TLAS __attribute__((address_space(3)))
constexpr int CSTR = 68, WBYTES = 64 * CSTR * 4, L_BYTES = 8 * WBYTES;
template <class Epi> __device__ __forceinline__ void tail_gemm(TLAS unsigned char* lds, const unsigned short* A, const unsigned short* Bt, const int K, const int n_colp, const Epi& E, const int wid, const int vcu, const int G) {
    const int lane = sba::fresh_lane(); const int l15 = lane & 15, fq = lane >> 4;
    const int kq = K >> 3, nks = kq >> 5, kw = wid * kq;
    for (int piece = vcu; piece < 16 * n_colp; piece += G) {
        const int rp = piece / n_colp, cp = piece - rp * n_colp, r0 = 16384 + 64 * rp;
        const unsigned short* ap = A + (size_t)(r0 + l15) * K + kw + 8 * fq;
        const unsigned short* bp[4];
#pragma unroll
        for (int ni = 0; ni < 4; ++ni) bp[ni] = Bt + (size_t)E.brow(cp, 16 * ni + l15) * K + kw + 8 * fq;
        f32x4 acc[4][4];
#pragma unroll
        for (int mi = 0; mi < 4; ++mi)
#pragma unroll
            for (int ni = 0; ni < 4; ++ni) acc[mi][ni] = (f32x4){0.f, 0.f, 0.f, 0.f};
#pragma nounroll
        for (int k0 = 0; k0 < nks; k0 += 4) {
            bf16x8 af[4][4], bfr[4][4];
#pragma unroll
            for (int ks = 0; ks < 4; ++ks) if (k0 + ks < nks) {
#pragma unroll
                for (int mi = 0; mi < 4; ++mi) af[ks][mi] = *(const bf16x8*)(ap + (size_t)mi * 16 * K + (k0 + ks) * 32);
#pragma unroll
                for (int ni = 0; ni < 4; ++ni) bfr[ks][ni] = *(const bf16x8*)(bp[ni] + (k0 + ks) * 32); }
#pragma unroll
            for (int ks = 0; ks < 4; ++ks) if (k0 + ks < nks) {
#pragma unroll
                for (int mi = 0; mi < 4; ++mi)
#pragma unroll
                    for (int ni = 0; ni < 4; ++ni) acc[mi][ni] = __builtin_amdgcn_mfma_f32_16x16x32_bf16(af[ks][mi], bfr[ks][ni], acc[mi][ni], 0, 0, 0); }
        }
#pragma unroll
        for (int mi = 0; mi < 4; ++mi)
#pragma unroll
            for (int ni = 0; ni < 4; ++ni) *(TLAS f32x4*)(lds + wid * WBYTES + ((16 * ni + l15) * CSTR + 4 * (4 * mi + fq)) * 4) = acc[mi][ni];
        __syncthreads();
        f32x4 s[2];
#pragma unroll
        for (int pass = 0; pass < 2; ++pass) { const int rq = wid + 8 * pass; s[pass] = (f32x4){0.f, 0.f, 0.f, 0.f};
#pragma unroll
            for (int w = 0; w < 8; ++w) s[pass] += *(const TLAS f32x4*)(lds + w * WBYTES + (lane * CSTR + 4 * rq) * 4); }
        E.piece(s, r0 + 4 * wid, cp, lane);
        __syncthreads();
    }
}
__device__ __forceinline__ float wsum(float v) {
#pragma unroll
    for (int o = 1; o < 64; o <<= 1) v += __shfl_xor(v, o);
    return v; }
__device__ __forceinline__ unsigned short f2bf16(float f) { return (unsigned short)(sba::cvtpk(f, 0.f) & 0xffffu); }
template <bool BASE_F32, bool RLO = true, bool WLO = true> struct TailRes {
    unsigned char* ws; const float* base_s  ;
    __device__ __forceinline__ int brow(int cp, int x) const { return 64 * cp + x; }
    __device__ __forceinline__ void piece(const f32x4 (&s)[2], int row0, int cp, int lane) const {
        unsigned short* HI = (unsigned short*)(ws + pg8::XWS_XN); unsigned short* LO = (unsigned short*)(ws + pg8::XWS_LO); float* stats = (float*)(ws + pg8::XWS_STATS);
        const int col = 64 * cp + lane;
        float x[8];
#pragma unroll
        for (int k = 0; k < 8; ++k) { const int row = row0 + 32 * (k >> 2) + (k & 3);
            if constexpr (BASE_F32) x[k] = base_s[(size_t)(row - 16384) * 1024 + col];
            else if constexpr (RLO) x[k] = __builtin_bit_cast(float, (unsigned)HI[(size_t)row * 1024 + col] << 16) + __builtin_bit_cast(float, (unsigned)LO[(size_t)row * 1024 + col] << 16);
            else x[k] = __builtin_bit_cast(float, (unsigned)HI[(size_t)row * 1024 + col] << 16); }
#pragma unroll
        for (int k = 0; k < 8; ++k) x[k] += s[k >> 2][k & 3];
#pragma unroll
        for (int k = 0; k < 8; ++k) { const int row = row0 + 32 * (k >> 2) + (k & 3);
            const unsigned short hi = f2bf16(x[k]); HI[(size_t)row * 1024 + col] = hi; if constexpr (WLO) LO[(size_t)row * 1024 + col] = f2bf16(x[k] - __builtin_bit_cast(float, (unsigned)hi << 16));
            const float ss = wsum(x[k] * x[k]);
            if (lane == 0) stats[(size_t)row * 16 + cp] = ss; }
    }
};
using TailRes0 = TailRes<true, false, false>; using TailResM = TailRes<false, false, false>; using TailResL = TailRes<false, false, true>;
struct TailInOdd {
    unsigned char* ws;
    __device__ __forceinline__ int brow(int cp, int x) const {
        if (cp < 8) return 64 * cp + x;
        if (cp < 24) { const int j = cp - 8, base = 512 + 256 * (j >> 2) + 32 * (j & 3); return x < 32 ? base + x : base + 128 + (x - 32); }
        return 1536 + 64 * (cp - 24) + x; }
    __device__ __forceinline__ void piece(const f32x4 (&s)[2], int row0, int cp, int lane) const {
        const float* stats = (const float*)(ws + pg8::XWS_STATS);
        unsigned short* GB = (unsigned short*)(ws + pg8::XWS_GLU); unsigned short* CX = (unsigned short*)(ws + pg8::XWS_Q); unsigned short* U = (unsigned short*)(ws + pg8::XWS_K);
        float st[8];
#pragma unroll
        for (int k = 0; k < 8; ++k) { const int row = row0 + 32 * (k >> 2) + (k & 3); st[k] = lane < 16 ? stats[(size_t)row * 16 + lane] : 0.f; }
#pragma unroll
        for (int k = 0; k < 8; ++k) { const int row = row0 + 32 * (k >> 2) + (k & 3);
            const float v = s[k >> 2][k & 3] * (1.0f / sqrtf(wsum(st[k]) * (1.0f / 1024.0f) + 1e-6f));
            if (cp < 8) GB[(size_t)row * 512 + 64 * cp + lane] = f2bf16(v);
            else if (cp < 24) { const float p = v * __shfl_xor(v, 32); if (lane < 32) CX[(size_t)row * 512 + 32 * (cp - 8) + lane] = f2bf16(p); }
            else U[(size_t)row * 512 + 64 * (cp - 24) + lane] = f2bf16(v); }
    }
};
#undef TLAS
}

struct Frame {
    LAS unsigned char* lds;
    volatile LAS unsigned* MISC;
    gu32* ctl;
    int wave;
    int vcu, G;
    __device__ __forceinline__ int lane_() const { int l; asm volatile("v_mbcnt_lo_u32_b32 %0, -1, 0\n\tv_mbcnt_hi_u32_b32 %0, -1, %0" : "=v"(l)); return l; }
    __device__ __forceinline__ int tid_() const { return wave * 64 + lane_(); }
};
struct Args { const void* in[25]; float* out; unsigned char* ws; int ph_lo, ph_hi; };
typedef const __attribute__((address_space(4))) Args CArgs;
__device__ __forceinline__ CArgs* argp() { CArgs* p = (CArgs*)__builtin_amdgcn_kernarg_segment_ptr(); asm volatile("" : "+s"(p)); return p; }

__device__ __forceinline__ float wave_sum(float v) {
#pragma unroll
    for (int o = 1; o < 64; o <<= 1) v += __shfl_xor(v, o);
    return v;
}
__device__ __forceinline__ int map_row(int mode, int n) {
    if (mode == 1) {
        if (n < 512) return (n >> 7) * 256 + (n & 127);
        if (n < 1024) { const int m = n - 512; return (m >> 7) * 256 + 128 + (m & 127); }
        return n;
    } else if (mode == 2) {
        if (n < 512) return n;
        if (n < 1024) { const int m = n - 512; return 512 + (m >> 7) * 256 + (m & 127); }
        if (n < 1536) { const int m = n - 1024; return 512 + (m >> 7) * 256 + 128 + (m & 127); }
        return n;
    } else if (mode == 3) {
        if (n < FFN) return (n >> 7) * 256 + (n & 127);
        const int m = n - FFN; return (m >> 7) * 256 + 128 + (m & 127);
    }
    return n;
}
__device__ __forceinline__ void p0_transpose_item(const float* W, int K, int N, bf16* WT, int mode, LAS float* scr, int item, int lane, const float* gk = nullptr) {
    const int nblk = N / 32, kb = item / nblk, nb = item % nblk, k0 = 64 * kb, n0 = 32 * nb;
    const int d0 = map_row(mode, n0);
    float wv[32];
#pragma unroll
    for (int i = 0; i < 32; ++i) wv[i] = __builtin_nontemporal_load(W + (size_t)(k0 + 2 * i + (lane >> 5)) * N + n0 + (lane & 31));
#pragma unroll
    for (int i = 0; i < 32; ++i) scr[(2 * i + (lane >> 5)) * 33 + (lane & 31)] = gk ? wv[i] * gk[k0 + 2 * i + (lane >> 5)] : wv[i];
    LDS_WAIT(); asm volatile("" ::: "memory");
    const int c = lane & 7;
#pragma unroll
    for (int j = 0; j < 4; ++j) { const int n = (lane >> 3) + 8 * j; const LAS float* s = scr + (8 * c) * 33 + n;
        v4u o; o.x = pk2(s[0 * 33], s[1 * 33]); o.y = pk2(s[2 * 33], s[3 * 33]); o.z = pk2(s[4 * 33], s[5 * 33]); o.w = pk2(s[6 * 33], s[7 * 33]);
        *(GAS v4u*)(WT + (size_t)(d0 + n) * K + k0 + 8 * c) = o; }
    LDS_WAIT(); asm volatile("" ::: "memory");
}
__device__ __forceinline__ void p0_fold_item(const float* pw, const float* psc, const float* wo, bf16* WT, int item, int lane) {
    const int g = item >> 8, cb = (item >> 4) & 15, nb = item & 15, n = nb * 64 + lane;
    float acc[8];
#pragma unroll
    for (int i = 0; i < 8; ++i) acc[i] = 0.f;
    const float* pwg = pw + ((size_t)g * 128 + cb * 8) * 128;
#pragma unroll 4
    for (int d = 0; d < 128; ++d) { const float w = wo[(size_t)(512 + g * 128 + d) * DM + n] * psc[g * 128 + d];
#pragma unroll
        for (int i = 0; i < 8; ++i) acc[i] += pwg[i * 128 + d] * w; }
    v4u o; o.x = pk2(acc[0], acc[1]); o.y = pk2(acc[2], acc[3]); o.z = pk2(acc[4], acc[5]); o.w = pk2(acc[6], acc[7]);
    *(GAS v4u*)(WT + (size_t)n * DM + 512 + g * 128 + cb * 8) = o;
}
__device__ __forceinline__ void p0_prologue(Frame& F, CArgs& a) {
    const int lane = F.lane_();
    LAS float* scr = (LAS float*)(F.lds + RING_OFF + F.wave * 16384);
    const int gw = F.vcu * NWAVES + F.wave, NGW = F.G * NWAVES;
    unsigned char* ws = a.ws;
    constexpr int I_IE = 16 * (N_IN_E / 32), I_OUT = 16 * 32, I_IO = 16 * (N_IN_O / 32), I_FI = 16 * (N_FF / 32), I_FO = (FFN / 64) * 32, I_FOLD = 4 * 16 * 16;
    constexpr int NITEMS = I_IE + I_OUT + I_OUT / 2 + I_FOLD + I_IO + 2 * I_FI + 2 * I_FO;
    for (int it = gw; it < NITEMS; it += NGW) {
        int r = it;
        if (r < I_IE) { p0_transpose_item((const float*)a.in[11], DM, N_IN_E, (bf16*)(ws + WS_WE_IN), 1, scr, r, lane, (const float*)a.in[8]); continue; } r -= I_IE;
        if (r < I_OUT) { p0_transpose_item((const float*)a.in[17], DM, DM, (bf16*)(ws + WS_WE_OUT), 0, scr, r, lane); continue; } r -= I_OUT;
        if (r < I_IO) { p0_transpose_item((const float*)a.in[18], DM, N_IN_O, (bf16*)(ws + WS_WO_IN), 2, scr, r, lane, (const float*)a.in[8] + DM); continue; } r -= I_IO;
        if (r < I_OUT / 2) { p0_transpose_item((const float*)a.in[22], DM, DM, (bf16*)(ws + WS_WO_OUT), 0, scr, r, lane); continue; } r -= I_OUT / 2;
        if (r < I_FOLD) { p0_fold_item((const float*)a.in[20], (const float*)a.in[21], (const float*)a.in[22], (bf16*)(ws + WS_WO_OUT), r, lane); continue; } r -= I_FOLD;
        if (r < 2 * I_FI) { const int l = r / I_FI; p0_transpose_item((const float*)a.in[23] + (size_t)l * DM * N_FF, DM, N_FF, (bf16*)(ws + WS_WF_IN + (size_t)l * 11 * MiB), 3, scr, r % I_FI, lane, (const float*)a.in[9] + l * DM); continue; } r -= 2 * I_FI;
        if (r < 2 * I_FO) { const int l = r / I_FO; p0_transpose_item((const float*)a.in[24] + (size_t)l * FFN * DM, FFN, DM, (bf16*)(ws + WS_WF_OUT + (size_t)l * 6 * MiB), 0, scr, r % I_FO, lane); continue; } r -= 2 * I_FO;
    }
    bf16* XN = (bf16*)(ws + WS_XN); float* stats = (float*)(ws + WS_STATS);
    for (int m0 = 2 * gw; m0 < MT; m0 += 2 * NGW) {
        f32x4 v[2][4];
#pragma unroll
        for (int r = 0; r < 2; ++r) { const int m = m0 + r;
            const float* xrow = m < MP ? (const float*)a.in[0] + (size_t)m * DM : (const float*)a.in[1] + (size_t)(m - MP) * DM;
#pragma unroll
            for (int j = 0; j < 4; ++j) v[r][j] = __builtin_nontemporal_load((const f32x4*)xrow + lane + 64 * j); }
#pragma unroll
        for (int r = 0; r < 2; ++r) { const int m = m0 + r; float s = 0.f;
#pragma unroll
            for (int j = 0; j < 4; ++j) s += (v[r][j].x * v[r][j].x + v[r][j].y * v[r][j].y) + (v[r][j].z * v[r][j].z + v[r][j].w * v[r][j].w);
            s = wave_sum(s);
            GAS unsigned long long* o8 = (GAS unsigned long long*)(XN + (size_t)m * DM) + lane;
#pragma unroll
            for (int j = 0; j < 4; ++j) { const f32x4 y = v[r][j]; o8[64 * j] = (unsigned long long)pk2(y.x, y.y) | ((unsigned long long)pk2(y.z, y.w) << 32); }
            if (lane < 16) stats[(size_t)m * 16 + lane] = lane == 0 ? s : 0.f; }
    }
}

__device__ __forceinline__ void conv_phase(Frame& F, CArgs& a) {
    const int lane = F.lane_(); const int tid = F.wave * 64 + lane, half = tid >> 8, cp = tid & 255, c0 = 2 * cp;
    const float* cw = (const float*)a.in[12]; const float* st = (const float*)a.in[4];
    const bf16* GLU = (const bf16*)(a.ws + WS_GLU); bf16* AB = (bf16*)(a.ws + WS_AB);
    float* conv_p = a.out + O_CONVP; float* conv_s = a.out + O_CONVS;
    f32x2 wv[CW];
#pragma unroll
    for (int t = 0; t < CW; ++t) wv[t] = *(const f32x2*)(cw + t * 512 + c0);
    const f32x2 cb = *(const f32x2*)((const float*)a.in[13] + c0), lg = *(const f32x2*)((const float*)a.in[14] + c0), lb = *(const f32x2*)((const float*)a.in[15] + c0);
    LAS float* red = (LAS float*)(F.lds + RING_OFF);
    int it_par = 0;
#define SLOT(i) (i)
    unsigned raw[38];
#define CONV_FETCH(gg) do { const int seq_ = (gg) >> 8, t0_ = ((gg) & 255) * 8; _Pragma("unroll") for (int i = 0; i < 38; ++i) { const int t = t0_ - 30 + i; \
        raw[i] = *(const unsigned*)(GLU + (size_t)(seq_ * SEQ + (t < 0 ? 0 : t)) * 512 + c0); } } while (0)
    { const int g0 = 2 * F.vcu + half; if (g0 < MP / 8) CONV_FETCH(g0); }
    for (int pair = F.vcu; pair < (MT / 8) / 2; pair += F.G) {
        const int g = 2 * pair + half;
        f32x2 xv[38]; int row0;
        if (g < MP / 8) {
            const int seq = g >> 8, t0 = (g & 255) * 8; row0 = seq * SEQ + t0;
#pragma unroll
            for (int i = 0; i < 38; ++i) { const unsigned v = (t0 - 30 + i) < 0 ? 0u : raw[i]; xv[i] = (f32x2){bflo(v), bfhi(v)}; }
            { const int gn = g + 2 * F.G; if (pair + F.G < (MT / 8) / 2 && gn < MP / 8) CONV_FETCH(gn); }
#pragma unroll
            for (int j = 0; j < 8; ++j) { const int t = t0 + j; if (t >= SEQ - 30) *(f32x2*)(conv_p + ((size_t)seq * 30 + (t - (SEQ - 30))) * 512 + c0) = xv[30 + j]; }
        } else {
            const int b = g - MP / 8; row0 = MP + b * 8;
#pragma unroll
            for (int i = 0; i < 30; ++i) xv[i] = *(const f32x2*)(st + ((size_t)b * 30 + i) * 512 + c0);
#pragma unroll
            for (int i = 30; i < 38; ++i) { const unsigned v = *(const unsigned*)(GLU + (size_t)(row0 + i - 30) * 512 + c0); xv[i] = (f32x2){bflo(v), bfhi(v)}; }
#pragma unroll
            for (int i = 8; i < 38; ++i) *(f32x2*)(conv_s + ((size_t)b * 30 + (i - 8)) * 512 + c0) = xv[i];
        }
        float a0[8], a1[8], sv[16];
#pragma unroll
        for (int j = 0; j < 8; ++j) { f32x2 s = cb;
#pragma unroll
            for (int t = 0; t < CW; ++t) s = __builtin_elementwise_fma(wv[t], xv[j + t], s);
            a0[j] = s.x; a1[j] = s.y; sv[2 * j] = s.x + s.y; sv[2 * j + 1] = s.x * s.x + s.y * s.y; }
#pragma unroll
        for (int k = 0; k < 8; ++k) { const bool up = (lane & 1) != 0; const float mine = up ? sv[2 * k + 1] : sv[2 * k], other = up ? sv[2 * k] : sv[2 * k + 1]; sv[k] = mine + __shfl_xor(other, 1); }
#pragma unroll
        for (int k = 0; k < 4; ++k) { const bool up = (lane & 2) != 0; const float mine = up ? sv[2 * k + 1] : sv[2 * k], other = up ? sv[2 * k] : sv[2 * k + 1]; sv[k] = mine + __shfl_xor(other, 2); }
#pragma unroll
        for (int k = 0; k < 2; ++k) { const bool up = (lane & 4) != 0; const float mine = up ? sv[2 * k + 1] : sv[2 * k], other = up ? sv[2 * k] : sv[2 * k + 1]; sv[k] = mine + __shfl_xor(other, 4); }
        { const bool up = (lane & 8) != 0; const float mine = up ? sv[1] : sv[0], other = up ? sv[0] : sv[1]; sv[0] = mine + __shfl_xor(other, 8); }
        float tot = sv[0]; tot += __shfl_xor(tot, 16); tot += __shfl_xor(tot, 32);
        LAS float* redb = red + (it_par & 1) * 128;
        if (lane < 16) redb[(half * 4 + (F.wave & 3)) * 16 + lane] = tot;
        __syncthreads();
#pragma unroll
        for (int j = 0; j < 8; ++j) {
            float s = 0.f, q = 0.f;
#pragma unroll
            for (int w = 0; w < 4; ++w) { s += redb[(half * 4 + w) * 16 + SLOT(2 * j)]; q += redb[(half * 4 + w) * 16 + SLOT(2 * j + 1)]; }
            const float mu = s * (1.f / 512.f), var = fmaxf(q * (1.f / 512.f) - mu * mu, 0.f), rstd = 1.0f / sqrtf(var + EPS);
            const float y0 = (a0[j] - mu) * rstd * lg.x + lb.x, y1 = (a1[j] - mu) * rstd * lg.y + lb.y;
            *(unsigned*)(AB + (size_t)(row0 + j) * DM + c0) = pk2(y0 * sigm(y0), y1 * sigm(y1));
        }
        ++it_par;
    }
#undef SLOT
#undef CONV_FETCH
}

constexpr int ATT_P_LDS = sba::P4_BYTES;
static_assert(ATT_P_LDS + sbs::L_SOLO_BYTES <= RING_BYTES, "attention LDS map");
__device__ __forceinline__ void attn_dual_phase(Frame& F) {
    if (F.tid_() == 0) *(LAS unsigned*)(F.lds + RING_OFF + sba::P4_BAR) = 0u;
    __syncthreads();
    if (F.wave < 4) {
        CArgs& a = *argp();
        const unsigned short* Q = (const unsigned short*)(a.ws + WS_Q); const unsigned short* Kb = (const unsigned short*)(a.ws + WS_K); const unsigned short* Vb = (const unsigned short*)(a.ws + WS_V);
        unsigned btarget = 0u;
        unsigned short* O = (unsigned short*)(a.ws + WS_AB) + 512;
        for (int p = F.vcu; p < NB * NH * 8; p += F.G) {
            const int bh = p >> 3, s = p & 7, b = bh >> 3, h = bh & 7;
            const float bias2 = ((const float*)a.in[16])[h] * LOG2E;
#pragma nounroll
            for (int k = 0; k < 2; ++k) sba::unitP4(b, h, k ? 15 - s : s, Q, Kb, Vb, O, bias2, F.lds + RING_OFF, F.wave, btarget);
        }
    } else {
        CArgs& a = *argp();
        for (int p = F.vcu; p < NDB * 2; p += F.G)
            sbs::unit<true>(p >> 1, p & 1, (const unsigned short*)(a.ws + WS_Q), (const unsigned short*)(a.ws + WS_K), (const unsigned short*)(a.ws + WS_V), (const float*)a.in[2], (const float*)a.in[3], (const int*)a.in[7], (const float*)a.in[16],
                            (unsigned short*)(a.ws + WS_AB), F.lds + RING_OFF + ATT_P_LDS, F.wave - 4);
    }
    __syncthreads();
}
template <int W> __device__ __forceinline__ void pool8(const float (&e0)[23], const float (&e1)[23], bf16* CDrow0, bool prompt, int ts) {
#pragma unroll
    for (int j = 0; j < 8; ++j) { float s0 = 0.f, s1 = 0.f;
#pragma unroll
        for (int i = 0; i < W; ++i) { s0 += e0[15 + j - i]; s1 += e1[15 + j - i]; }
        int cnt = W; if (prompt && ts + j + 1 < W) cnt = ts + j + 1;
        const float inv = 1.0f / (float)cnt;
        *(unsigned*)(CDrow0 + (size_t)j * DM) = pk2(s0 * inv - e0[15 + j], s1 * inv - e1[15 + j]); }
}
__device__ __forceinline__ void mix_odd_phase(Frame& F, CArgs& a) {
    const int tid = F.tid_(), half = tid >> 8, cp = tid & 255, c0 = 2 * cp, gi = c0 >> 7;
    const bf16* GB = (const bf16*)(a.ws + WS_GB); const bf16* CX = (const bf16*)(a.ws + WS_CX); const bf16* U = (const bf16*)(a.ws + WS_U); bf16* CD = (bf16*)(a.ws + WS_CDD);
    const float* st_sc = (const float*)a.in[5]; const float* st_pl = (const float*)a.in[6]; const float* ccw = (const float*)a.in[19];
    float* sc_p = a.out + O_SCP; float* sc_s = a.out + O_SCS; float* pool_p = a.out + O_POOLP; float* pool_s = a.out + O_POOLS;
    const f32x2 cw0 = *(const f32x2*)(ccw + c0), cw1 = *(const f32x2*)(ccw + 512 + c0), cw2 = *(const f32x2*)(ccw + 1024 + c0);
    for (int pair = F.vcu; pair < (MT / 8) / 2; pair += F.G) {
        const int g = 2 * pair + half; const bool prompt = g < MP / 8;
        int rowbase, ts, b = 0, seq = 0;
        if (prompt) { seq = g >> 8; ts = (g & 255) * 8; rowbase = seq * SEQ; } else { b = g - MP / 8; rowbase = MP + b * 8; ts = 0; }
        float e0[23], e1[23], x0[10], x1[10];
        if (prompt) {
#pragma unroll
            for (int i = 0; i < 23; ++i) { const int t = ts - 15 + i; unsigned w = __builtin_nontemporal_load((const unsigned*)(U + (size_t)(rowbase + (t < 0 ? 0 : t)) * 512 + c0)); w = t < 0 ? 0u : w; e0[i] = bflo(w); e1[i] = bfhi(w); }
#pragma unroll
            for (int i = 0; i < 10; ++i) { const int t = ts - 2 + i; unsigned w = __builtin_nontemporal_load((const unsigned*)(CX + (size_t)(rowbase + (t < 0 ? 0 : t)) * 512 + c0)); w = t < 0 ? 0u : w; x0[i] = bflo(w); x1[i] = bfhi(w); }
        } else {
#pragma unroll
            for (int i = 0; i < 15; ++i) { const f32x2 w = *(const f32x2*)(st_pl + ((size_t)b * 15 + i) * 512 + c0); e0[i] = w.x; e1[i] = w.y; }
#pragma unroll
            for (int i = 15; i < 23; ++i) { const unsigned w = *(const unsigned*)(U + (size_t)(rowbase + i - 15) * 512 + c0); e0[i] = bflo(w); e1[i] = bfhi(w); }
#pragma unroll
            for (int i = 0; i < 2; ++i) { const f32x2 w = *(const f32x2*)(st_sc + ((size_t)b * 2 + i) * 512 + c0); x0[i] = w.x; x1[i] = w.y; }
#pragma unroll
            for (int i = 2; i < 10; ++i) { const unsigned w = *(const unsigned*)(CX + (size_t)(rowbase + i - 2) * 512 + c0); x0[i] = bflo(w); x1[i] = bfhi(w); }
        }
        bf16* CDr = CD + (size_t)(rowbase + ts) * DM;
        unsigned gw[8];
#pragma unroll
        for (int j = 0; j < 8; ++j) gw[j] = __builtin_nontemporal_load((const unsigned*)(GB + (size_t)(rowbase + ts + j) * 512 + c0));
#pragma unroll
        for (int j = 0; j < 8; ++j)
            *(unsigned*)(CDr + (size_t)j * DM + c0) = pk2(bflo(gw[j]) * (cw0.x * x0[j] + cw1.x * x0[j + 1] + cw2.x * x0[j + 2]), bfhi(gw[j]) * (cw0.y * x1[j] + cw1.y * x1[j + 1] + cw2.y * x1[j + 2]));
        bf16* CDp = CDr + 512 + c0;
        if (gi == 0) pool8<2>(e0, e1, CDp, prompt, ts); else if (gi == 1) pool8<4>(e0, e1, CDp, prompt, ts); else if (gi == 2) pool8<8>(e0, e1, CDp, prompt, ts); else pool8<16>(e0, e1, CDp, prompt, ts);
        if (prompt) {
            if (ts + 7 >= SEQ - 15) {
#pragma unroll
                for (int j = 0; j < 8; ++j) { const int t = ts + j;
                    if (t >= SEQ - 15) *(f32x2*)(pool_p + ((size_t)seq * 15 + t - (SEQ - 15)) * 512 + c0) = (f32x2){e0[15 + j], e1[15 + j]};
                    if (t >= SEQ - 2) *(f32x2*)(sc_p + ((size_t)seq * 2 + t - (SEQ - 2)) * 512 + c0) = (f32x2){x0[2 + j], x1[2 + j]}; } }
        } else {
#pragma unroll
            for (int i = 0; i < 15; ++i) *(f32x2*)(pool_s + ((size_t)b * 15 + i) * 512 + c0) = (f32x2){e0[8 + i], e1[8 + i]};
            *(f32x2*)(sc_s + ((size_t)b * 2 + 0) * 512 + c0) = (f32x2){x0[8], x1[8]}; *(f32x2*)(sc_s + ((size_t)b * 2 + 1) * 512 + c0) = (f32x2){x0[9], x1[9]};
        }
    }
}
__device__ __forceinline__ void final_norm_phase(Frame& F, CArgs& a) {
    const int lane = F.lane_();
    const int gw = F.vcu * NWAVES + F.wave, NGW = F.G * NWAVES;
    const float* gf = (const float*)a.in[10]; const float* stats = (const float*)(a.ws + WS_STATS);
    const bf16* HI = (const bf16*)(a.ws + WS_XN);
    f32x4 gv[4];
#pragma unroll
    for (int j = 0; j < 4; ++j) gv[j] = *((const f32x4*)gf + lane + 64 * j);
    for (int m0 = gw; m0 < MT; m0 += 3 * NGW) {
        v2u h[3][4]; float s[3];
#pragma unroll
        for (int u = 0; u < 3; ++u) { const int m = (m0 + u * NGW) < MT ? (m0 + u * NGW) : m0;
            s[u] = stats[(size_t)m * 16 + (lane & 15)];
            const v2u* hr = (const v2u*)(HI + (size_t)m * DM) + lane;
#pragma unroll
            for (int j = 0; j < 4; ++j) h[u][j] = __builtin_nontemporal_load(hr + 64 * j); }
#pragma unroll
        for (int u = 0; u < 3; ++u) { const int m = m0 + u * NGW;
            float t = s[u]; t += __shfl_xor(t, 1); t += __shfl_xor(t, 2); t += __shfl_xor(t, 4); t += __shfl_xor(t, 8);
            const float r = 1.0f / sqrtf(t * (1.f / 1024.f) + EPS);
            if (m < MT) { f32x4* yr = (f32x4*)(a.out + (size_t)m * DM) + lane;
#pragma unroll
                for (int j = 0; j < 4; ++j) { const f32x4 x = {bflo(h[u][j].x), bfhi(h[u][j].x), bflo(h[u][j].y), bfhi(h[u][j].y)}; yr[64 * j] = x * r * gv[j]; } } }
    }
}

#ifndef MK_PER_PHASE
#define MK_PER_PHASE 0
#endif
constexpr int N_PHASES = 12;
__global__ void __launch_bounds__(NWAVES * 64, 2) mk_fwd(Args args) {
    extern __shared__ __attribute__((aligned(16))) unsigned char lds[];
    Frame F;
    F.lds = (LAS unsigned char*)lds;
    F.MISC = (volatile LAS unsigned*)(F.lds + MISC_OFF);
    F.wave = __builtin_amdgcn_readfirstlane((int)threadIdx.x >> 6);
    F.G = gridDim.x; { const int bx = blockIdx.x; F.vcu = (F.G % 8 == 0) ? (bx % 8) * (F.G / 8) + bx / 8 : bx; }
#define ARGP() argp()
    F.ctl = (gu32*)(ARGP()->ws + WS_CTL);
    for (int u = F.tid_(); u < (LDS_BYTES - LDSCTL_OFF) / 4; u += NWAVES * 64) ((LAS unsigned*)(F.lds + LDSCTL_OFF))[u] = 0u;
    __syncthreads();
    XcdBarrier bar; bar.bar = (unsigned*)(F.ctl + CW_BAR); bar.x = 0; bar.st = nullptr; bar.wv = F.wave;
    if (!MK_PER_PHASE) bar = xcd_barrier_post((unsigned*)(F.ctl + CW_BAR), F.MISC + 8, F.wave);
    const int lo = ARGP()->ph_lo, hi = ARGP()->ph_hi;
#define IN(k) (lo <= (k) && (k) < hi)
#define SEAM(k) do { if (IN(k) && IN((k) + 1)) xcd_barrier(bar); } while (0)
#define TAIL_PHASE(EPI, Aoff, Boff, KK, NCP, ...) do { CArgs* A_ = ARGP(); unsigned char* ws = A_->ws; (void)ws; static_assert(tg::L_BYTES <= RING_BYTES, "tail LDS"); \
        tg::EPI E{__VA_ARGS__}; tg::tail_gemm<tg::EPI>(F.lds + RING_OFF, (const unsigned short*)(ws + (Aoff)), (const unsigned short*)(ws + (Boff)), (KK), (NCP), E, F.wave, F.vcu, F.G); } while (0)
#define GEMM_PHASE(EPI, MM, Aoff, Boff, NN, KK, ...) do { CArgs* A_ = ARGP(); unsigned char* ws = A_->ws; (void)ws; \
        pg8::Gemm g{(const bf16*)(ws + (Aoff)), (const bf16*)(ws + (Boff)), (MM), (NN), (KK)}; pg8::StaticOrder S; S.init((MM), (NN), F.G, (int)blockIdx.x); \
        pg8::EPI E{__VA_ARGS__}; if constexpr (pg8::EPI::ROWSCALE) pg8::prefetch_rowscale(F.lds + RING_OFF, (const float*)(ws + WS_STATS), S, F.tid_(), F.wave); \
        pg8::gemm_phase<pg8::EPI, pg8::StaticOrder, true, true>(F.lds + RING_OFF, g, S, E, F.wave); } while (0)

    if (IN(0)) {
#ifndef NO_P0
        p0_prologue(F, *ARGP());
#endif
    } SEAM(0);
    if (IN(1)) GEMM_PHASE(EpiInEven, MT, WS_XN, WS_WE_IN, N_IN_E, DM, ws, A_->out, F.lds + RING_OFF); SEAM(1);
    if (IN(2)) {
#ifndef NO_CONV
        conv_phase(F, *ARGP());
        __syncthreads();
#endif
#ifndef NO_ATTN
        attn_dual_phase(F);
#endif
    } SEAM(2);
    if (IN(3)) { GEMM_PHASE(EpiResM, MP, WS_AB, WS_WE_OUT, DM, DM, ws, (const float*)nullptr, (const float*)nullptr);
        TAIL_PHASE(TailResM, WS_AB, WS_WE_OUT, DM, 16, ws, (const float*)nullptr); } SEAM(3);
    if (IN(4)) GEMM_PHASE(EpiFfn, MT, WS_XN, WS_WF_IN, N_FF, DM, ws, F.lds + RING_OFF); SEAM(4);
    if (IN(5)) { GEMM_PHASE(EpiResM, MP, WS_ACT, WS_WF_OUT, DM, FFN, ws, (const float*)nullptr, (const float*)nullptr);
        TAIL_PHASE(TailResM, WS_ACT, WS_WF_OUT, FFN, 16, ws, (const float*)nullptr); } SEAM(5);
    if (IN(6)) { GEMM_PHASE(EpiInOdd, MP, WS_XN, WS_WO_IN, N_IN_O, DM, ws, F.lds + RING_OFF);
        TAIL_PHASE(TailInOdd, WS_XN, WS_WO_IN, DM, 32, ws); } SEAM(6);
    if (IN(7)) {
#ifndef NO_ODD
        mix_odd_phase(F, *ARGP());
#endif
    } SEAM(7);
    if (IN(8)) { GEMM_PHASE(EpiResM, MP, WS_CDD, WS_WO_OUT, DM, DM, ws, (const float*)nullptr, (const float*)nullptr);
        TAIL_PHASE(TailResM, WS_CDD, WS_WO_OUT, DM, 16, ws, (const float*)nullptr); } SEAM(8);
    if (IN(9)) GEMM_PHASE(EpiFfn, MT, WS_XN, WS_WF_IN + 11 * MiB, N_FF, DM, ws, F.lds + RING_OFF); SEAM(9);
    if (IN(10)) { GEMM_PHASE(EpiResM, MP, WS_ACT, WS_WF_OUT + 6 * MiB, DM, FFN, ws, (const float*)nullptr, (const float*)nullptr);
        TAIL_PHASE(TailResM, WS_ACT, WS_WF_OUT + 6 * MiB, FFN, 16, ws, (const float*)nullptr); } SEAM(10);
    if (IN(11)) final_norm_phase(F, *ARGP());


#undef IN
#undef SEAM
#undef GEMM_PHASE
#undef TAIL_PHASE
#undef ARGP
}

extern "C" void kernel_launch(void* const* d_in, const int* in_sizes, int n_in, void* d_out, int out_size, void* d_ws, size_t ws_size, hipStream_t stream) {
    static int grid = 0;
    if (grid == 0) {
        if (n_in != 25 || out_size != (int)O_END || ws_size < WS_END) { fprintf(stderr, "kernel_launch: unexpected shapes (n_in %d, out %d, ws %zu); nothing launched\n", n_in, out_size, ws_size); grid = -1; return; }
        int dev = 0, cus = 0, per_cu = 0;
        if (hipGetDevice(&dev) != hipSuccess || hipDeviceGetAttribute(&cus, hipDeviceAttributeMultiprocessorCount, dev) != hipSuccess) { grid = -1; return; }
        if (hipFuncSetAttribute((const void*)mk_fwd, hipFuncAttributeMaxDynamicSharedMemorySize, LDS_BYTES) != hipSuccess) { fprintf(stderr, "kernel_launch: hipFuncSetAttribute failed\n"); grid = -1; return; }
        if (hipOccupancyMaxActiveBlocksPerMultiprocessor(&per_cu, (const void*)mk_fwd, NWAVES * 64, LDS_BYTES) != hipSuccess || per_cu < 1) { fprintf(stderr, "kernel_launch: occupancy query reports %d workgroups per CU\n", per_cu); }
        (void)hipGetLastError();
        grid = cus;
    }
    if (grid < 0) return;
    if (hipMemsetAsync((char*)d_ws + WS_CTL, 0, CTL_ZERO_BYTES, stream) != hipSuccess) return;
    Args a{};
    for (int i = 0; i < 25; ++i) a.in[i] = d_in[i];
    a.out = (float*)d_out; a.ws = (unsigned char*)d_ws;
#if MK_PER_PHASE
    for (int p = 0; p < N_PHASES; ++p) { a.ph_lo = p; a.ph_hi = p + 1; hipLaunchKernelGGL(mk_fwd, dim3(grid), dim3(NWAVES * 64), LDS_BYTES, stream, a); }
#else
    a.ph_lo = 0; a.ph_hi = N_PHASES;
    hipLaunchKernelGGL(mk_fwd, dim3(grid), dim3(NWAVES * 64), LDS_BYTES, stream, a);
#endif
}
```

Measured before the change: 1.165 ms.

## Fuse decode-row slab into main GEMM tiles, defer weight prep into idle CUs, tidy reductions

Folds the leftover decode rows (the tail after the full 256-row prompt tiles) into the main persistent GEMM loop as a small extra MFMA slab, replacing separate tail phases for the residual and odd-input projections. Weight-folding work from the prologue is deferred onto workgroups that would otherwise idle during the even-input and FFN-input GEMMs. The change also rewrites wave_sum with DPP plus readlane, uses the hardware bf16 pack conversion, restructures the pooling-weight fold via LDS, adds a conv role into the attention phase, and retunes the layernorm/swish epilogue. These aim to remove tail-phase barriers and serial prologue time, at the cost of extra register and LDS pressure in the GEMM inner loop and more complex synchronisation.

```diff
diff --git a/kernel.hip b/kernel.hip
--- a/kernel.hip
+++ b/kernel.hip
@@ -102,6 +102,25 @@
 struct EpiInOdd {
     static constexpr bool PERM = true, AFTER_DRAIN = false, INIT_ACC = false, ROWSCALE = true;
     unsigned char* ws; PG8_LAS unsigned char* lds;
+    static __device__ __forceinline__ int lane_now() { int l; asm volatile("v_mbcnt_lo_u32_b32 %0, -1, 0\n\tv_mbcnt_hi_u32_b32 %0, -1, %0" : "=v"(l)); return l; }
+    __device__ __forceinline__ void pre_slab(const Unit& u, int wr, int wc, int, int) const {
+        const float* stats = (const float*)(ws + XWS_STATS); const int ln = lane_now();
+        const f32x4* p = (const f32x4*)(stats + (size_t)(NROWS_P + 16 * u.pm + (ln & 15)) * 16);
+        const f32x4 a = p[0], b = p[1], c = p[2], d = p[3];
+        const float s = ((a[0] + a[1]) + (a[2] + a[3])) + ((b[0] + b[1]) + (b[2] + b[3])) + ((c[0] + c[1]) + (c[2] + c[3])) + ((d[0] + d[1]) + (d[2] + d[3]));
+        ((PG8_LAS float*)(lds + RS_OFF + 2048))[(wr * 4 + wc) * 64 + ln] = 1.0f / sqrtf(s * (1.0f / 1024.0f) + RMS_EPS);
+    }
+    __device__ __forceinline__ void slab_out(const f32x4 (&s)[2], const Unit& u, int wr, int wc, int fr, int fq) const {
+        const float r = ((const PG8_LAS float*)(lds + RS_OFF + 2048))[(wr * 4 + wc) * 64 + lane_now()];
+        bf16_t* GB = (bf16_t*)(ws + XWS_GLU); bf16_t* CX = (bf16_t*)(ws + XWS_Q); bf16_t* U = (bf16_t*)(ws + XWS_K);
+        const size_t row = (size_t)(NROWS_P + 16 * u.pm + fr); const int cw = wc * 32 + 8 * fq + 4 * wr, pn = u.pn;
+        if (pn >= 2 && pn < 6) { const f32x4 o = s[0] * s[1] * (r * r); f32x2 w; w.x = __builtin_bit_cast(float, cvt_pk_bf16(o[0], o[1])); w.y = __builtin_bit_cast(float, cvt_pk_bf16(o[2], o[3]));
+            *(f32x2*)(CX + row * 512 + (pn - 2) * 128 + cw) = w; }
+        else { bf16_t* O = pn < 2 ? GB : U; const int colt = (pn & 1) * 256;
+#pragma unroll
+            for (int bj = 0; bj < 2; ++bj) { const f32x4 o = s[bj] * r; f32x2 w; w.x = __builtin_bit_cast(float, cvt_pk_bf16(o[0], o[1])); w.y = __builtin_bit_cast(float, cvt_pk_bf16(o[2], o[3]));
+                *(f32x2*)(O + row * 512 + colt + bj * HALF + cw) = w; } }
+    }
     __device__ __forceinline__ void operator()(const f32x4 (&acc)[2][2][4][2], const Unit& u, int wr, int wc, int fr, int fq) const {
         const float* stats = (const float*)(ws + XWS_STATS); bf16_t* GB = (bf16_t*)(ws + XWS_GLU); bf16_t* CX = (bf16_t*)(ws + XWS_Q); bf16_t* U = (bf16_t*)(ws + XWS_K);
         float rs[2][4]; load_rowscale(rs, lds, u, wr, fr);
@@ -170,6 +189,24 @@
                         if constexpr (RLO) join8(*(const u32x4e*)(HI + o), *(const u32x4e*)(LO + o), acc[ai][bj][m][0], acc[ai][bj][m][1]);
                         else { const u32x4e hi = *(const u32x4e*)(HI + o); acc[ai][bj][m][0] = (f32x4){bf_lo_(hi.x), bf_hi_(hi.x), bf_lo_(hi.y), bf_hi_(hi.y)}; acc[ai][bj][m][1] = (f32x4){bf_lo_(hi.z), bf_hi_(hi.z), bf_lo_(hi.w), bf_hi_(hi.w)}; } } } }
     }
+    __device__ __forceinline__ void init_slab(f32x4 (&s)[2], const Unit& u, int wr, int wc, int fr, int fq) const {
+        const bf16_t* HI = (const bf16_t*)(ws + XWS_XN);
+        const u32x4e hi = *(const u32x4e*)(HI + (size_t)(NROWS_P + 16 * u.pm + fr) * 1024 + u.pn * BM + wr * HALF + wc * 32 + 8 * fq);
+        s[0] = (f32x4){bf_lo_(hi.x), bf_hi_(hi.x), bf_lo_(hi.y), bf_hi_(hi.y)}; s[1] = (f32x4){bf_lo_(hi.z), bf_hi_(hi.z), bf_lo_(hi.w), bf_hi_(hi.w)};
+    }
+    __device__ __forceinline__ void slab_store(const f32x4 (&s)[2], const Unit& u, int wr, int wc, int fr, int fq, PG8_LAS unsigned char* lds) const {
+        bf16_t* HI = (bf16_t*)(ws + XWS_XN);
+        *(u32x4e*)(HI + (size_t)(NROWS_P + 16 * u.pm + fr) * 1024 + u.pn * BM + wr * HALF + wc * 32 + 8 * fq) = pack8(s[0], s[1]);
+        const f32x4 x0 = s[0], x1 = s[1];
+        float ss = (x0[0] * x0[0] + x0[1] * x0[1]) + (x0[2] * x0[2] + x0[3] * x0[3]) + (x1[0] * x1[0] + x1[1] * x1[1]) + (x1[2] * x1[2] + x1[3] * x1[3]);
+        ss += __shfl_xor(ss, 16); ss += __shfl_xor(ss, 32);
+        PG8_LAS float* X = (PG8_LAS float*)(lds + RS_OFF);
+        if (fq == 0) X[(wr * 4 + wc) * 16 + fr] = ss;
+    }
+    __device__ __forceinline__ void slab_stats(const Unit& u, int wr, int wc, int fr, int fq, PG8_LAS unsigned char* lds) const {
+        float* stats = (float*)(ws + XWS_STATS); const PG8_LAS float* X = (const PG8_LAS float*)(lds + RS_OFF);
+        if (wr == 0 && fq == 0) stats[(size_t)(NROWS_P + 16 * u.pm + fr) * 16 + 4 * u.pn + wc] = X[wc * 16 + fr] + X[(4 + wc) * 16 + fr];
+    }
     __device__ __forceinline__ void operator()(const f32x4 (&acc)[2][2][4][2], const Unit& u, int wr, int wc, int fr, int fq) const {
         bf16_t* HI = (bf16_t*)(ws + XWS_XN); bf16_t* LO = (bf16_t*)(ws + XWS_LO); float* stats = (float*)(ws + XWS_STATS);
         const int col0 = u.pn * BM + wc * 32 + 8 * fq;
@@ -188,7 +225,7 @@
 };
 using EpiRes0 = EpiRes<true, false, false>; using EpiResM = EpiRes<false, false, false>; using EpiResL = EpiRes<false, false, true>;
 
-template <class Epi, class Sched, bool ALIGN_EPI = false, bool SP2 = false>
+template <class Epi, class Sched, bool ALIGN_EPI = false, bool SP2 = false, int SLAB = 0>
 __device__ __forceinline__ void gemm_phase(PG8_LAS unsigned char* lds, const Gemm g, const Sched& S, const Epi& E, const int wid) {
     int lane_v; asm volatile("v_mbcnt_lo_u32_b32 %0, -1, 0\n\tv_mbcnt_hi_u32_b32 %0, -1, %0" : "=v"(lane_v)); const int lane = lane_v, tid = wid * 64 + lane, wr = wid >> 2, wc = wid & 3, fr = lane & 15, fq = lane >> 4;
     const int K = g.K, nt = K / BK;
@@ -209,6 +246,13 @@
 #define PG8_LDB(dst, b, h) do { _Pragma("unroll") for (int n = 0; n < 2; ++n) _Pragma("unroll") for (int k = 0; k < 2; ++k) dst[n][k] = *(const PG8_LAS bf16x8*)(lds + PG8_SB(b, h) + boff + n * 2048 + k * 1024); } while (0)
 #define PG8_MMA(ai, bj, At, Bt) do { __builtin_amdgcn_s_setprio(1); _Pragma("unroll") for (int m = 0; m < 4; ++m) _Pragma("unroll") for (int n = 0; n < 2; ++n) _Pragma("unroll") for (int k = 0; k < 2; ++k) \
         acc[ai][bj][m][n] = __builtin_amdgcn_mfma_f32_16x16x32_bf16(Bt[n][k], At[m][k], acc[ai][bj][m][n], 0, 0, 0); __builtin_amdgcn_s_setprio(0); } while (0)
+#define PG8_SL(b) (131072 + 4096 + (b) * 2048)
+#define PG8_STAGE_S(b, gbase) do { if constexpr (SLAB != 0) { if (wid < 2) __builtin_amdgcn_global_load_lds((const unsigned*)((const char*)(gbase) + voffA[0]), (PG8_LAS unsigned*)(lds + PG8_SL(b) + ldsw), 16, 0, 0); } } while (0)
+#define PG8_LDS_S(b) do { if constexpr (SLAB != 0) { Sf[0] = *(const PG8_LAS bf16x8*)(lds + PG8_SL(b) + soff); Sf[1] = *(const PG8_LAS bf16x8*)(lds + PG8_SL(b) + soff + 1024); } } while (0)
+#define PG8_MMA_S() do { if constexpr (SLAB == 1) { __builtin_amdgcn_s_setprio(1); if (wr == 0) { _Pragma("unroll") for (int n = 0; n < 2; ++n) _Pragma("unroll") for (int k = 0; k < 2; ++k) accS[n] = __builtin_amdgcn_mfma_f32_16x16x32_bf16(B0[n][k], Sf[k], accS[n], 0, 0, 0); } \
+        else { _Pragma("unroll") for (int n = 0; n < 2; ++n) _Pragma("unroll") for (int k = 0; k < 2; ++k) accS[n] = __builtin_amdgcn_mfma_f32_16x16x32_bf16(B1[n][k], Sf[k], accS[n], 0, 0, 0); } __builtin_amdgcn_s_setprio(0); } \
+    else if constexpr (SLAB == 2) { __builtin_amdgcn_s_setprio(1); if (wr == 0) { _Pragma("unroll") for (int k = 0; k < 2; ++k) { accS[0] = __builtin_amdgcn_mfma_f32_16x16x32_bf16(B0[0][k], Sf[k], accS[0], 0, 0, 0); accS[1] = __builtin_amdgcn_mfma_f32_16x16x32_bf16(B1[0][k], Sf[k], accS[1], 0, 0, 0); } } \
+        else { _Pragma("unroll") for (int k = 0; k < 2; ++k) { accS[0] = __builtin_amdgcn_mfma_f32_16x16x32_bf16(B0[1][k], Sf[k], accS[0], 0, 0, 0); accS[1] = __builtin_amdgcn_mfma_f32_16x16x32_bf16(B1[1][k], Sf[k], accS[1], 0, 0, 0); } } __builtin_amdgcn_s_setprio(0); } } while (0)
 #define PG8_WAIT_V(n) asm volatile("s_waitcnt vmcnt(" #n ")" ::: "memory")
 #define PG8_WAIT_L(n) asm volatile("s_waitcnt lgkmcnt(" #n ")" ::: "memory")
 #define PG8_BAR __builtin_amdgcn_s_barrier()
@@ -225,14 +269,18 @@
 #pragma unroll
                 for (int n = 0; n < 2; ++n) acc[a][b][m][n] = (f32x4){0.f, 0.f, 0.f, 0.f};
     if constexpr (Epi::INIT_ACC) E.init(acc, cur, wr, wc, fr, fq);
+    f32x4 accS[2]; bf16x8 Sf[2]; const int soff = lds_byte(fr, fq * 8);
+    if constexpr (SLAB != 0) { static_assert(SP2 && ALIGN_EPI && !Epi::AFTER_DRAIN, "slab"); accS[0] = (f32x4){0.f, 0.f, 0.f, 0.f}; accS[1] = (f32x4){0.f, 0.f, 0.f, 0.f}; if constexpr (SLAB == 1 && Epi::INIT_ACC) E.init_slab(accS, cur, wr, wc, fr, fq); if constexpr (SLAB == 2) E.pre_slab(cur, wr, wc, fr, fq); }
     bf16x8 At[4][2], B0[2][2], B1[2][2];
     const char* cA = (const char*)g.A + (size_t)cur.pm * tstep; const char* cB = (const char*)g.Bt + (size_t)cur.pn * tstep;
+    const size_t sstep = (size_t)16 * K * 2;
+    const char* cS = (const char*)g.A + (size_t)16384 * K * 2 + (size_t)cur.pm * sstep;
     S.a_ready(cur);
     if constexpr (SP2) {
-        PG8_STAGE(PG8_SB(0, 0), cB, voffB); PG8_STAGE(PG8_SB(0, 1), cB + hstep, voffB); PG8_STAGE(PG8_SA(0, 0), cA, voffA); PG8_STAGE(PG8_SA(0, 1), cA + hstep, voffA);
+        PG8_STAGE_S(0, cS); PG8_STAGE(PG8_SB(0, 0), cB, voffB); PG8_STAGE(PG8_SB(0, 1), cB + hstep, voffB); PG8_STAGE(PG8_SA(0, 0), cA, voffA); PG8_STAGE(PG8_SA(0, 1), cA + hstep, voffA);
         if (wr == 1) PG8_BAR;
         PG8_WAIT_V(2); PG8_BAR;
-        PG8_STAGE(PG8_SB(1, 0), cB + kstep, voffB); PG8_STAGE(PG8_SA(1, 0), cA + kstep, voffA); PG8_STAGE(PG8_SB(1, 1), cB + hstep + kstep, voffB);
+        PG8_STAGE_S(1, cS + kstep); PG8_STAGE(PG8_SB(1, 0), cB + kstep, voffB); PG8_STAGE(PG8_SA(1, 0), cA + kstep, voffA); PG8_STAGE(PG8_SB(1, 1), cB + hstep + kstep, voffB);
         PG8_WAIT_V(6); PG8_BAR;
     } else {
         PG8_STAGE(PG8_SB(0, 0), cB, voffB); PG8_STAGE(PG8_SA(0, 0), cA, voffA); PG8_STAGE(PG8_SB(0, 1), cB + hstep, voffB); PG8_STAGE(PG8_SA(0, 1), cA + hstep, voffA);
@@ -244,20 +292,22 @@
     for (;;) {
         const bool has_next = S.next(ui + 1, nxt);
         const char* nA = has_next ? (const char*)g.A + (size_t)nxt.pm * tstep : cA; const char* nB = has_next ? (const char*)g.Bt + (size_t)nxt.pn * tstep : cB;
+        const char* nS = has_next ? (const char*)g.A + (size_t)16384 * K * 2 + (size_t)nxt.pm * sstep : cS;
         for (int t = 0; t < nt; t += 2) {
             const bool last = (t == nt - 2);
             const char* a1 = cA + (size_t)(t + 1) * kstep;
             const char* a2 = last ? nA : cA + (size_t)(t + 2) * kstep; const char* b2 = last ? nB : cB + (size_t)(t + 2) * kstep;
             const char* a3 = a2 + kstep; const char* b3 = b2 + kstep;
+            const char* s2 = last ? nS : cS + (size_t)(t + 2) * kstep; const char* s3 = s2 + kstep;
             if (last && has_next) S.a_ready(nxt);
             if constexpr (SP2) {
-            PG8_LDB(B0, 0, 0); PG8_LDB(B1, 0, 1); PG8_SCHED; PG8_LDA(At, 0, 0); PG8_STAGE(PG8_SA(1, 1), a1 + hstep, voffA);
-            PG8_WAIT_V(8); PG8_WAIT_L(0); PG8_BAR; PG8_MMA(0, 0, At, B0); PG8_MMA(0, 1, At, B1); PG8_BAR; PG8_SCHED;
-            PG8_LDA(At, 0, 1); PG8_STAGE(PG8_SB(0, 0), b2, voffB); PG8_STAGE(PG8_SB(0, 1), b2 + hstep, voffB); PG8_STAGE(PG8_SA(0, 0), a2, voffA);
+            PG8_LDB(B0, 0, 0); PG8_LDB(B1, 0, 1); PG8_SCHED; PG8_LDA(At, 0, 0); PG8_LDS_S(0); PG8_STAGE(PG8_SA(1, 1), a1 + hstep, voffA);
+            PG8_WAIT_V(8); PG8_WAIT_L(0); PG8_BAR; PG8_MMA(0, 0, At, B0); PG8_MMA(0, 1, At, B1); PG8_MMA_S(); PG8_BAR; PG8_SCHED;
+            PG8_LDA(At, 0, 1); PG8_STAGE_S(0, s2); PG8_STAGE(PG8_SB(0, 0), b2, voffB); PG8_STAGE(PG8_SB(0, 1), b2 + hstep, voffB); PG8_STAGE(PG8_SA(0, 0), a2, voffA);
             PG8_WAIT_V(8); PG8_WAIT_L(0); PG8_BAR; PG8_MMA(1, 0, At, B0); PG8_MMA(1, 1, At, B1); PG8_BAR; PG8_SCHED;
-            PG8_LDB(B0, 1, 0); PG8_LDB(B1, 1, 1); PG8_SCHED; PG8_LDA(At, 1, 0); PG8_STAGE(PG8_SA(0, 1), a2 + hstep, voffA);
-            PG8_WAIT_V(8); PG8_WAIT_L(0); PG8_BAR; PG8_MMA(0, 0, At, B0); PG8_MMA(0, 1, At, B1); PG8_BAR; PG8_SCHED;
-            PG8_LDA(At, 1, 1); PG8_STAGE(PG8_SB(1, 0), b3, voffB); PG8_STAGE(PG8_SB(1, 1), b3 + hstep, voffB); PG8_STAGE(PG8_SA(1, 0), a3, voffA);
+            PG8_LDB(B0, 1, 0); PG8_LDB(B1, 1, 1); PG8_SCHED; PG8_LDA(At, 1, 0); PG8_LDS_S(1); PG8_STAGE(PG8_SA(0, 1), a2 + hstep, voffA);
+            PG8_WAIT_V(8); PG8_WAIT_L(0); PG8_BAR; PG8_MMA(0, 0, At, B0); PG8_MMA(0, 1, At, B1); PG8_MMA_S(); PG8_BAR; PG8_SCHED;
+            PG8_LDA(At, 1, 1); PG8_STAGE_S(1, s3); PG8_STAGE(PG8_SB(1, 0), b3, voffB); PG8_STAGE(PG8_SB(1, 1), b3 + hstep, voffB); PG8_STAGE(PG8_SA(1, 0), a3, voffA);
             PG8_WAIT_V(8); PG8_WAIT_L(0); PG8_BAR; PG8_MMA(1, 0, At, B0); PG8_MMA(1, 1, At, B1); PG8_BAR; PG8_SCHED;
             } else {
             PG8_LDB(B0, 0, 0); PG8_SCHED; PG8_LDA(At, 0, 0); PG8_STAGE(PG8_SA(1, 1), a1 + hstep, voffA);
@@ -280,6 +330,8 @@
         }
         if constexpr (ALIGN_EPI) { if (wr == 0) PG8_BAR; }
         if constexpr (!Epi::AFTER_DRAIN) { E(acc, cur, wr, wc, fr, fq); S.done(cur); }
+        if constexpr (SLAB == 1) { E.slab_store(accS, cur, wr, wc, fr, fq, lds); PG8_WAIT_L(0); PG8_BAR; E.slab_stats(cur, wr, wc, fr, fq, lds); }
+        if constexpr (SLAB == 2) E.slab_out(accS, cur, wr, wc, fr, fq);
         if (!has_next) break;
 #pragma unroll
         for (int a = 0; a < 2; ++a)
@@ -290,6 +342,7 @@
 #pragma unroll
                     for (int n = 0; n < 2; ++n) acc[a][b][m][n] = (f32x4){0.f, 0.f, 0.f, 0.f};
         if constexpr (Epi::INIT_ACC) E.init(acc, nxt, wr, wc, fr, fq);
+        if constexpr (SLAB != 0) { accS[0] = (f32x4){0.f, 0.f, 0.f, 0.f}; accS[1] = (f32x4){0.f, 0.f, 0.f, 0.f}; if constexpr (SLAB == 1 && Epi::INIT_ACC) E.init_slab(accS, nxt, wr, wc, fr, fq); if constexpr (SLAB == 2) E.pre_slab(nxt, wr, wc, fr, fq); cS = nS; }
         cur = nxt; cA = nA; cB = nB; ++ui;
         if constexpr (ALIGN_EPI) { if (wr == 1) PG8_BAR; }
     }
@@ -303,6 +356,10 @@
 #undef PG8_LDA
 #undef PG8_LDB
 #undef PG8_MMA
+#undef PG8_SL
+#undef PG8_STAGE_S
+#undef PG8_LDS_S
+#undef PG8_MMA_S
 #undef PG8_WAIT_V
 #undef PG8_WAIT_L
 #undef PG8_BAR
@@ -351,6 +408,8 @@
 #define VM_WAIT() asm volatile("s_waitcnt vmcnt(0)" ::: "memory")
 __device__ __forceinline__ unsigned f2bf(float f) { unsigned u = __builtin_bit_cast(unsigned, f); return (u + 0x7fffu + ((u >> 16) & 1u)) >> 16; }
 __device__ __forceinline__ unsigned pk2(float lo, float hi) { return f2bf(lo) | (f2bf(hi) << 16); }
+typedef float pkf2_t __attribute__((ext_vector_type(2))); typedef __bf16 pkb2_t __attribute__((ext_vector_type(2)));
+__device__ __forceinline__ unsigned pk2h(float lo, float hi) { pkf2_t v = {lo, hi}; pkb2_t b = __builtin_convertvector(v, pkb2_t); return __builtin_bit_cast(unsigned, b); }
 __device__ __forceinline__ float bf2f(unsigned b) { return __builtin_bit_cast(float, b << 16); }
 __device__ __forceinline__ float bflo(unsigned w) { return __builtin_bit_cast(float, w << 16); }
 __device__ __forceinline__ float bfhi(unsigned w) { return __builtin_bit_cast(float, w & 0xffff0000u); }
@@ -913,9 +972,12 @@
 __device__ __forceinline__ CArgs* argp() { CArgs* p = (CArgs*)__builtin_amdgcn_kernarg_segment_ptr(); asm volatile("" : "+s"(p)); return p; }
 
 __device__ __forceinline__ float wave_sum(float v) {
-#pragma unroll
-    for (int o = 1; o < 64; o <<= 1) v += __shfl_xor(v, o);
-    return v;
+#define WS_DPP(x, ctrl) __builtin_bit_cast(float, __builtin_amdgcn_update_dpp(0, __builtin_bit_cast(int, (x)), (ctrl), 0xf, 0xf, true))
+    v += WS_DPP(v, 0xB1); v += WS_DPP(v, 0x4E); v += WS_DPP(v, 0x141); v += WS_DPP(v, 0x140);
+#undef WS_DPP
+    const int iv = __builtin_bit_cast(int, v);
+    const float r0 = __builtin_bit_cast(float, __builtin_amdgcn_readlane(iv, 0)), r1 = __builtin_bit_cast(float, __builtin_amdgcn_readlane(iv, 16)), r2 = __builtin_bit_cast(float, __builtin_amdgcn_readlane(iv, 32)), r3 = __builtin_bit_cast(float, __builtin_amdgcn_readlane(iv, 48));
+    return (r0 + r1) + (r2 + r3);
 }
 __device__ __forceinline__ int map_row(int mode, int n) {
     if (mode == 1) {
@@ -949,58 +1011,90 @@
         *(GAS v4u*)(WT + (size_t)(d0 + n) * K + k0 + 8 * c) = o; }
     LDS_WAIT(); asm volatile("" ::: "memory");
 }
-__device__ __forceinline__ void p0_fold_item(const float* pw, const float* psc, const float* wo, bf16* WT, int item, int lane) {
+__device__ __forceinline__ void p0_fold_item(const float* pw, const float* psc, const float* wo, bf16* WT, LAS float* scr, int item, int lane) {
     const int g = item >> 8, cb = (item >> 4) & 15, nb = item & 15, n = nb * 64 + lane;
+    const float* pwg = pw + ((size_t)g * 128 + cb * 8) * 128;
+    { f32x4 pv[4];
+#pragma unroll
+      for (int k = 0; k < 4; ++k) pv[k] = *(const f32x4*)(pwg + 256 * k + 4 * lane);
+      const f32x4 sc = *(const f32x4*)(psc + g * 128 + ((4 * lane) & 127));
+#pragma unroll
+      for (int k = 0; k < 4; ++k) *(LAS f32x4*)(scr + 256 * k + 4 * lane) = pv[k] * sc; }
+    LDS_WAIT(); asm volatile("" ::: "memory");
     float acc[8];
 #pragma unroll
     for (int i = 0; i < 8; ++i) acc[i] = 0.f;
-    const float* pwg = pw + ((size_t)g * 128 + cb * 8) * 128;
-#pragma unroll 4
-    for (int d = 0; d < 128; ++d) { const float w = wo[(size_t)(512 + g * 128 + d) * DM + n] * psc[g * 128 + d];
-#pragma unroll
-        for (int i = 0; i < 8; ++i) acc[i] += pwg[i * 128 + d] * w; }
+    const float* wop = wo + (size_t)(512 + g * 128) * DM + n;
+#pragma nounroll
+    for (int h = 0; h < 4; ++h) {
+        float w[32];
+#pragma unroll
+        for (int d = 0; d < 32; ++d) w[d] = wop[(size_t)(32 * h + d) * DM];
+        const LAS float* sp = scr + 32 * h;
+#pragma unroll
+        for (int d4 = 0; d4 < 8; ++d4) {
+#pragma unroll
+            for (int i = 0; i < 8; ++i) { const f32x4 p = *(const LAS f32x4*)(sp + i * 128 + 4 * d4);
+                acc[i] += (p[0] * w[4 * d4] + p[1] * w[4 * d4 + 1]) + (p[2] * w[4 * d4 + 2] + p[3] * w[4 * d4 + 3]); }
+            __builtin_amdgcn_sched_barrier(0); } }
     v4u o; o.x = pk2(acc[0], acc[1]); o.y = pk2(acc[2], acc[3]); o.z = pk2(acc[4], acc[5]); o.w = pk2(acc[6], acc[7]);
     *(GAS v4u*)(WT + (size_t)n * DM + 512 + g * 128 + cb * 8) = o;
-}
-__device__ __forceinline__ void p0_prologue(Frame& F, CArgs& a) {
+    LDS_WAIT(); asm volatile("" ::: "memory");
+}
+template <int SEG> __device__ __forceinline__ void p0_weights(Frame& F, CArgs& a, bool deferred, int rank, int nworkers) {
     const int lane = F.lane_();
     LAS float* scr = (LAS float*)(F.lds + RING_OFF + F.wave * 16384);
+    unsigned char* ws = a.ws;
+    constexpr int I_IE = 16 * (N_IN_E / 32), I_OUT = 16 * 32, I_IO = 16 * (N_IN_O / 32), I_FI = 16 * (N_FF / 32), I_FO = (FFN / 64) * 32, I_FOLD = 4 * 16 * 16;
+    if constexpr (SEG == 0) {
+        for (int it = rank; it < I_IE + I_IO + I_FOLD + I_FI; it += nworkers) { int r = it;
+            if (r < I_IE) { p0_transpose_item((const float*)a.in[11], DM, N_IN_E, (bf16*)(ws + WS_WE_IN), 1, scr, r, lane, (const float*)a.in[8]); continue; } r -= I_IE;
+            if (r < I_IO) { p0_transpose_item((const float*)a.in[18], DM, N_IN_O, (bf16*)(ws + WS_WO_IN), 2, scr, r, lane, (const float*)a.in[8] + DM); continue; } r -= I_IO;
+            if (r < I_FOLD) { p0_fold_item((const float*)a.in[20], (const float*)a.in[21], (const float*)a.in[22], (bf16*)(ws + WS_WO_OUT), scr, r, lane); continue; } r -= I_FOLD;
+            p0_transpose_item((const float*)a.in[23] + (size_t)DM * N_FF, DM, N_FF, (bf16*)(ws + WS_WF_IN + 11 * MiB), 3, scr, r, lane, (const float*)a.in[9] + DM); }
+    }
+    if (SEG == 1 || (SEG == 0 && !deferred)) {
+        for (int it = rank; it < I_OUT + I_FI + I_OUT / 2; it += nworkers) { int r = it;
+            if (r < I_OUT) { p0_transpose_item((const float*)a.in[17], DM, DM, (bf16*)(ws + WS_WE_OUT), 0, scr, r, lane); continue; } r -= I_OUT;
+            if (r < I_FI) { p0_transpose_item((const float*)a.in[23], DM, N_FF, (bf16*)(ws + WS_WF_IN), 3, scr, r, lane, (const float*)a.in[9]); continue; } r -= I_FI;
+            p0_transpose_item((const float*)a.in[22], DM, DM, (bf16*)(ws + WS_WO_OUT), 0, scr, r, lane); }
+    }
+    if (SEG == 2 || (SEG == 0 && !deferred)) {
+        for (int r = rank; r < I_FO; r += nworkers) p0_transpose_item((const float*)a.in[24], FFN, DM, (bf16*)(ws + WS_WF_OUT), 0, scr, r, lane);
+    }
+    if (SEG == 3 || (SEG == 0 && !deferred)) {
+        for (int r = rank; r < I_FO; r += nworkers) p0_transpose_item((const float*)a.in[24] + (size_t)FFN * DM, FFN, DM, (bf16*)(ws + WS_WF_OUT + 6 * MiB), 0, scr, r, lane);
+    }
+}
+__device__ __forceinline__ void p0_prologue(Frame& F, CArgs& a, bool deferred) {
+    const int lane = F.lane_();
     const int gw = F.vcu * NWAVES + F.wave, NGW = F.G * NWAVES;
     unsigned char* ws = a.ws;
-    constexpr int I_IE = 16 * (N_IN_E / 32), I_OUT = 16 * 32, I_IO = 16 * (N_IN_O / 32), I_FI = 16 * (N_FF / 32), I_FO = (FFN / 64) * 32, I_FOLD = 4 * 16 * 16;
-    constexpr int NITEMS = I_IE + I_OUT + I_OUT / 2 + I_FOLD + I_IO + 2 * I_FI + 2 * I_FO;
-    for (int it = gw; it < NITEMS; it += NGW) {
-        int r = it;
-        if (r < I_IE) { p0_transpose_item((const float*)a.in[11], DM, N_IN_E, (bf16*)(ws + WS_WE_IN), 1, scr, r, lane, (const float*)a.in[8]); continue; } r -= I_IE;
-        if (r < I_OUT) { p0_transpose_item((const float*)a.in[17], DM, DM, (bf16*)(ws + WS_WE_OUT), 0, scr, r, lane); continue; } r -= I_OUT;
-        if (r < I_IO) { p0_transpose_item((const float*)a.in[18], DM, N_IN_O, (bf16*)(ws + WS_WO_IN), 2, scr, r, lane, (const float*)a.in[8] + DM); continue; } r -= I_IO;
-        if (r < I_OUT / 2) { p0_transpose_item((const float*)a.in[22], DM, DM, (bf16*)(ws + WS_WO_OUT), 0, scr, r, lane); continue; } r -= I_OUT / 2;
-        if (r < I_FOLD) { p0_fold_item((const float*)a.in[20], (const float*)a.in[21], (const float*)a.in[22], (bf16*)(ws + WS_WO_OUT), r, lane); continue; } r -= I_FOLD;
-        if (r < 2 * I_FI) { const int l = r / I_FI; p0_transpose_item((const float*)a.in[23] + (size_t)l * DM * N_FF, DM, N_FF, (bf16*)(ws + WS_WF_IN + (size_t)l * 11 * MiB), 3, scr, r % I_FI, lane, (const float*)a.in[9] + l * DM); continue; } r -= 2 * I_FI;
-        if (r < 2 * I_FO) { const int l = r / I_FO; p0_transpose_item((const float*)a.in[24] + (size_t)l * FFN * DM, FFN, DM, (bf16*)(ws + WS_WF_OUT + (size_t)l * 6 * MiB), 0, scr, r % I_FO, lane); continue; } r -= 2 * I_FO;
-    }
+    p0_weights<0>(F, a, deferred, gw, NGW);
     bf16* XN = (bf16*)(ws + WS_XN); float* stats = (float*)(ws + WS_STATS);
-    for (int m0 = 2 * gw; m0 < MT; m0 += 2 * NGW) {
-        f32x4 v[2][4];
-#pragma unroll
-        for (int r = 0; r < 2; ++r) { const int m = m0 + r;
+    static_assert(MT % 4 == 0 && MP % 4 == 0, "row quads");
+    for (int m0 = 4 * gw; m0 < MT; m0 += 4 * NGW) {
+        f32x4 v[4][4];
+#pragma unroll
+        for (int r = 0; r < 4; ++r) { const int m = m0 + r;
             const float* xrow = m < MP ? (const float*)a.in[0] + (size_t)m * DM : (const float*)a.in[1] + (size_t)(m - MP) * DM;
 #pragma unroll
             for (int j = 0; j < 4; ++j) v[r][j] = __builtin_nontemporal_load((const f32x4*)xrow + lane + 64 * j); }
 #pragma unroll
-        for (int r = 0; r < 2; ++r) { const int m = m0 + r; float s = 0.f;
+        for (int r = 0; r < 4; ++r) { const int m = m0 + r; float s = 0.f;
 #pragma unroll
             for (int j = 0; j < 4; ++j) s += (v[r][j].x * v[r][j].x + v[r][j].y * v[r][j].y) + (v[r][j].z * v[r][j].z + v[r][j].w * v[r][j].w);
             s = wave_sum(s);
             GAS unsigned long long* o8 = (GAS unsigned long long*)(XN + (size_t)m * DM) + lane;
 #pragma unroll
-            for (int j = 0; j < 4; ++j) { const f32x4 y = v[r][j]; o8[64 * j] = (unsigned long long)pk2(y.x, y.y) | ((unsigned long long)pk2(y.z, y.w) << 32); }
+            for (int j = 0; j < 4; ++j) { const f32x4 y = v[r][j]; o8[64 * j] = (unsigned long long)pk2h(y.x, y.y) | ((unsigned long long)pk2h(y.z, y.w) << 32); }
             if (lane < 16) stats[(size_t)m * 16 + lane] = lane == 0 ? s : 0.f; }
     }
 }
 
+constexpr int CONV_PA = 3;
 __device__ __forceinline__ void conv_phase(Frame& F, CArgs& a) {
-    const int lane = F.lane_(); const int tid = F.wave * 64 + lane, half = tid >> 8, cp = tid & 255, c0 = 2 * cp;
+    const int lane = F.lane_(); const int half = F.wave >> 2, cp = (F.wave & 3) * 64 + lane, c0 = 2 * cp;
     const float* cw = (const float*)a.in[12]; const float* st = (const float*)a.in[4];
     const bf16* GLU = (const bf16*)(a.ws + WS_GLU); bf16* AB = (bf16*)(a.ws + WS_AB);
     float* conv_p = a.out + O_CONVP; float* conv_s = a.out + O_CONVS;
@@ -1015,14 +1109,17 @@
 #define CONV_FETCH(gg) do { const int seq_ = (gg) >> 8, t0_ = ((gg) & 255) * 8; _Pragma("unroll") for (int i = 0; i < 38; ++i) { const int t = t0_ - 30 + i; \
         raw[i] = *(const unsigned*)(GLU + (size_t)(seq_ * SEQ + (t < 0 ? 0 : t)) * 512 + c0); } } while (0)
     { const int g0 = 2 * F.vcu + half; if (g0 < MP / 8) CONV_FETCH(g0); }
-    for (int pair = F.vcu; pair < (MT / 8) / 2; pair += F.G) {
+    for (int pair = F.vcu; pair < CONV_PA * F.G; pair += F.G) {
         const int g = 2 * pair + half;
         f32x2 xv[38]; int row0;
         if (g < MP / 8) {
             const int seq = g >> 8, t0 = (g & 255) * 8; row0 = seq * SEQ + t0;
 #pragma unroll
-            for (int i = 0; i < 38; ++i) { const unsigned v = (t0 - 30 + i) < 0 ? 0u : raw[i]; xv[i] = (f32x2){bflo(v), bfhi(v)}; }
-            { const int gn = g + 2 * F.G; if (pair + F.G < (MT / 8) / 2 && gn < MP / 8) CONV_FETCH(gn); }
+            for (int i = 0; i < 38; ++i) xv[i] = (f32x2){bflo(raw[i]), bfhi(raw[i])};
+            if (t0 < 30) {
+#pragma unroll
+                for (int i = 0; i < 30; ++i) if (t0 - 30 + i < 0) xv[i] = (f32x2){0.f, 0.f}; }
+            { const int gn = g + 2 * F.G; if (pair + F.G < CONV_PA * F.G && gn < MP / 8) CONV_FETCH(gn); }
 #pragma unroll
             for (int j = 0; j < 8; ++j) { const int t = t0 + j; if (t >= SEQ - 30) *(f32x2*)(conv_p + ((size_t)seq * 30 + (t - (SEQ - 30))) * 512 + c0) = xv[30 + j]; }
         } else {
@@ -1034,12 +1131,12 @@
 #pragma unroll
             for (int i = 8; i < 38; ++i) *(f32x2*)(conv_s + ((size_t)b * 30 + (i - 8)) * 512 + c0) = xv[i];
         }
-        float a0[8], a1[8], sv[16];
+        f32x2 av[8]; float sv[16];
 #pragma unroll
         for (int j = 0; j < 8; ++j) { f32x2 s = cb;
 #pragma unroll
             for (int t = 0; t < CW; ++t) s = __builtin_elementwise_fma(wv[t], xv[j + t], s);
-            a0[j] = s.x; a1[j] = s.y; sv[2 * j] = s.x + s.y; sv[2 * j + 1] = s.x * s.x + s.y * s.y; }
+            av[j] = s; sv[2 * j] = s.x + s.y; sv[2 * j + 1] = s.x * s.x + s.y * s.y; }
 #pragma unroll
         for (int k = 0; k < 8; ++k) { const bool up = (lane & 1) != 0; const float mine = up ? sv[2 * k + 1] : sv[2 * k], other = up ? sv[2 * k] : sv[2 * k + 1]; sv[k] = mine + __shfl_xor(other, 1); }
 #pragma unroll
@@ -1051,14 +1148,88 @@
         LAS float* redb = red + (it_par & 1) * 128;
         if (lane < 16) redb[(half * 4 + (F.wave & 3)) * 16 + lane] = tot;
         __syncthreads();
+        f32x4 st4[4];
+#pragma unroll
+        for (int k = 0; k < 4; ++k) { const LAS f32x4* rp = (const LAS f32x4*)(redb + half * 64) + k; st4[k] = (rp[0] + rp[4]) + (rp[8] + rp[12]); }
 #pragma unroll
         for (int j = 0; j < 8; ++j) {
-            float s = 0.f, q = 0.f;
-#pragma unroll
-            for (int w = 0; w < 4; ++w) { s += redb[(half * 4 + w) * 16 + SLOT(2 * j)]; q += redb[(half * 4 + w) * 16 + SLOT(2 * j + 1)]; }
-            const float mu = s * (1.f / 512.f), var = fmaxf(q * (1.f / 512.f) - mu * mu, 0.f), rstd = 1.0f / sqrtf(var + EPS);
-            const float y0 = (a0[j] - mu) * rstd * lg.x + lb.x, y1 = (a1[j] - mu) * rstd * lg.y + lb.y;
-            *(unsigned*)(AB + (size_t)(row0 + j) * DM + c0) = pk2(y0 * sigm(y0), y1 * sigm(y1));
+            const float s = st4[(2 * j) >> 2][(2 * j) & 3], q = st4[(2 * j + 1) >> 2][(2 * j + 1) & 3];
+            const float mu = s * (1.f / 512.f), var = fmaxf(q * (1.f / 512.f) - mu * mu, 0.f), rstd = __builtin_amdgcn_rsqf(var + EPS);
+            const f32x2 y = (av[j] - mu) * (lg * rstd) + lb;
+            const f32x2 t = y * -LOG2E; const f32x2 e = {ex2(t.x), ex2(t.y)}; const f32x2 d = e + 1.0f;
+            const f32x2 o = y * (f32x2){__builtin_amdgcn_rcpf(d.x), __builtin_amdgcn_rcpf(d.y)};
+            *(unsigned*)(AB + (size_t)(row0 + j) * DM + c0) = sba::cvtpk(o.x, o.y);
+        }
+        ++it_par;
+    }
+#undef SLOT
+#undef CONV_FETCH
+}
+__device__ __forceinline__ void conv_role4(Frame& F, CArgs& a, LAS unsigned* bcnt, unsigned& btarget) {
+    const int lane = F.lane_(); const int cp = (F.wave & 3) * 64 + lane, c0 = 2 * cp;
+    const float* cw = (const float*)a.in[12]; const float* st = (const float*)a.in[4];
+    const bf16* GLU = (const bf16*)(a.ws + WS_GLU); bf16* AB = (bf16*)(a.ws + WS_AB);
+    float* conv_p = a.out + O_CONVP; float* conv_s = a.out + O_CONVS;
+    f32x2 wv[CW];
+#pragma unroll
+    for (int t = 0; t < CW; ++t) wv[t] = *(const f32x2*)(cw + t * 512 + c0);
+    const f32x2 cb = *(const f32x2*)((const float*)a.in[13] + c0), lg = *(const f32x2*)((const float*)a.in[14] + c0), lb = *(const f32x2*)((const float*)a.in[15] + c0);
+    LAS float* red = (LAS float*)(F.lds + RING_OFF);
+    int it_par = 0;
+#define SLOT(i) (i)
+    unsigned raw[38];
+#define CONV_FETCH(gg) do { const int seq_ = (gg) >> 8, t0_ = ((gg) & 255) * 8; _Pragma("unroll") for (int i = 0; i < 38; ++i) { const int t = t0_ - 30 + i; \
+        raw[i] = *(const unsigned*)(GLU + (size_t)(seq_ * SEQ + (t < 0 ? 0 : t)) * 512 + c0); } } while (0)
+    { const int g0 = 2 * CONV_PA * F.G + F.vcu; if (g0 < MP / 8) CONV_FETCH(g0); }
+    for (int g = 2 * CONV_PA * F.G + F.vcu; g < MT / 8; g += F.G) {
+        f32x2 xv[38]; int row0;
+        if (g < MP / 8) {
+            const int seq = g >> 8, t0 = (g & 255) * 8; row0 = seq * SEQ + t0;
+#pragma unroll
+            for (int i = 0; i < 38; ++i) xv[i] = (f32x2){bflo(raw[i]), bfhi(raw[i])};
+            if (t0 < 30) {
+#pragma unroll
+                for (int i = 0; i < 30; ++i) if (t0 - 30 + i < 0) xv[i] = (f32x2){0.f, 0.f}; }
+            { const int gn = g + F.G; if (gn < MP / 8) CONV_FETCH(gn); }
+#pragma unroll
+            for (int j = 0; j < 8; ++j) { const int t = t0 + j; if (t >= SEQ - 30) *(f32x2*)(conv_p + ((size_t)seq * 30 + (t - (SEQ - 30))) * 512 + c0) = xv[30 + j]; }
+        } else {
+            const int b = g - MP / 8; row0 = MP + b * 8;
+#pragma unroll
+            for (int i = 0; i < 30; ++i) xv[i] = *(const f32x2*)(st + ((size_t)b * 30 + i) * 512 + c0);
+#pragma unroll
+            for (int i = 30; i < 38; ++i) { const unsigned v = *(const unsigned*)(GLU + (size_t)(row0 + i - 30) * 512 + c0); xv[i] = (f32x2){bflo(v), bfhi(v)}; }
+#pragma unroll
+            for (int i = 8; i < 38; ++i) *(f32x2*)(conv_s + ((size_t)b * 30 + (i - 8)) * 512 + c0) = xv[i];
+        }
+        f32x2 av[8]; float sv[16];
+#pragma unroll
+        for (int j = 0; j < 8; ++j) { f32x2 s = cb;
+#pragma unroll
+            for (int t = 0; t < CW; ++t) s = __builtin_elementwise_fma(wv[t], xv[j + t], s);
+            av[j] = s; sv[2 * j] = s.x + s.y; sv[2 * j + 1] = s.x * s.x + s.y * s.y; }
+#pragma unroll
+        for (int k = 0; k < 8; ++k) { const bool up = (lane & 1) != 0; const float mine = up ? sv[2 * k + 1] : sv[2 * k], other = up ? sv[2 * k] : sv[2 * k + 1]; sv[k] = mine + __shfl_xor(other, 1); }
+#pragma unroll
+        for (int k = 0; k < 4; ++k) { const bool up = (lane & 2) != 0; const float mine = up ? sv[2 * k + 1] : sv[2 * k], other = up ? sv[2 * k] : sv[2 * k + 1]; sv[k] = mine + __shfl_xor(other, 2); }
+#pragma unroll
+        for (int k = 0; k < 2; ++k) { const bool up = (lane & 4) != 0; const float mine = up ? sv[2 * k + 1] : sv[2 * k], other = up ? sv[2 * k] : sv[2 * k + 1]; sv[k] = mine + __shfl_xor(other, 4); }
+        { const bool up = (lane & 8) != 0; const float mine = up ? sv[1] : sv[0], other = up ? sv[0] : sv[1]; sv[0] = mine + __shfl_xor(other, 8); }
+        float tot = sv[0]; tot += __shfl_xor(tot, 16); tot += __shfl_xor(tot, 32);
+        LAS float* redb = red + (it_par & 1) * 64;
+        if (lane < 16) redb[(F.wave & 3) * 16 + lane] = tot;
+        sba::bar4(bcnt, btarget, lane);
+        f32x4 st4[4];
+#pragma unroll
+        for (int k = 0; k < 4; ++k) { const LAS f32x4* rp = (const LAS f32x4*)redb + k; st4[k] = (rp[0] + rp[4]) + (rp[8] + rp[12]); }
+#pragma unroll
+        for (int j = 0; j < 8; ++j) {
+            const float s = st4[(2 * j) >> 2][(2 * j) & 3], q = st4[(2 * j + 1) >> 2][(2 * j + 1) & 3];
+            const float mu = s * (1.f / 512.f), var = fmaxf(q * (1.f / 512.f) - mu * mu, 0.f), rstd = __builtin_amdgcn_rsqf(var + EPS);
+            const f32x2 y = (av[j] - mu) * (lg * rstd) + lb;
+            const f32x2 t = y * -LOG2E; const f32x2 e = {ex2(t.x), ex2(t.y)}; const f32x2 d = e + 1.0f;
+            const f32x2 o = y * (f32x2){__builtin_amdgcn_rcpf(d.x), __builtin_amdgcn_rcpf(d.y)};
+            *(unsigned*)(AB + (size_t)(row0 + j) * DM + c0) = sba::cvtpk(o.x, o.y);
         }
         ++it_par;
     }
@@ -1082,6 +1253,7 @@
 #pragma nounroll
             for (int k = 0; k < 2; ++k) sba::unitP4(b, h, k ? 15 - s : s, Q, Kb, Vb, O, bias2, F.lds + RING_OFF, F.wave, btarget);
         }
+        conv_role4(F, a, (LAS unsigned*)(F.lds + RING_OFF + sba::P4_BAR), btarget);
     } else {
         CArgs& a = *argp();
         for (int p = F.vcu; p < NDB * 2; p += F.G)
@@ -1097,10 +1269,10 @@
         for (int i = 0; i < W; ++i) { s0 += e0[15 + j - i]; s1 += e1[15 + j - i]; }
         int cnt = W; if (prompt && ts + j + 1 < W) cnt = ts + j + 1;
         const float inv = 1.0f / (float)cnt;
-        *(unsigned*)(CDrow0 + (size_t)j * DM) = pk2(s0 * inv - e0[15 + j], s1 * inv - e1[15 + j]); }
+        *(unsigned*)(CDrow0 + (size_t)j * DM) = pk2h(s0 * inv - e0[15 + j], s1 * inv - e1[15 + j]); }
 }
 __device__ __forceinline__ void mix_odd_phase(Frame& F, CArgs& a) {
-    const int tid = F.tid_(), half = tid >> 8, cp = tid & 255, c0 = 2 * cp, gi = c0 >> 7;
+    const int half = F.wave >> 2, cp = (F.wave & 3) * 64 + F.lane_(), c0 = 2 * cp, gi = c0 >> 7;
     const bf16* GB = (const bf16*)(a.ws + WS_GB); const bf16* CX = (const bf16*)(a.ws + WS_CX); const bf16* U = (const bf16*)(a.ws + WS_U); bf16* CD = (bf16*)(a.ws + WS_CDD);
     const float* st_sc = (const float*)a.in[5]; const float* st_pl = (const float*)a.in[6]; const float* ccw = (const float*)a.in[19];
     float* sc_p = a.out + O_SCP; float* sc_s = a.out + O_SCS; float* pool_p = a.out + O_POOLP; float* pool_s = a.out + O_POOLS;
@@ -1131,7 +1303,7 @@
         for (int j = 0; j < 8; ++j) gw[j] = __builtin_nontemporal_load((const unsigned*)(GB + (size_t)(rowbase + ts + j) * 512 + c0));
 #pragma unroll
         for (int j = 0; j < 8; ++j)
-            *(unsigned*)(CDr + (size_t)j * DM + c0) = pk2(bflo(gw[j]) * (cw0.x * x0[j] + cw1.x * x0[j + 1] + cw2.x * x0[j + 2]), bfhi(gw[j]) * (cw0.y * x1[j] + cw1.y * x1[j + 1] + cw2.y * x1[j + 2]));
+            *(unsigned*)(CDr + (size_t)j * DM + c0) = pk2h(bflo(gw[j]) * (cw0.x * x0[j] + cw1.x * x0[j + 1] + cw2.x * x0[j + 2]), bfhi(gw[j]) * (cw0.y * x1[j] + cw1.y * x1[j + 1] + cw2.y * x1[j + 2]));
         bf16* CDp = CDr + 512 + c0;
         if (gi == 0) pool8<2>(e0, e1, CDp, prompt, ts); else if (gi == 1) pool8<4>(e0, e1, CDp, prompt, ts); else if (gi == 2) pool8<8>(e0, e1, CDp, prompt, ts); else pool8<16>(e0, e1, CDp, prompt, ts);
         if (prompt) {
@@ -1191,6 +1363,8 @@
     XcdBarrier bar; bar.bar = (unsigned*)(F.ctl + CW_BAR); bar.x = 0; bar.st = nullptr; bar.wv = F.wave;
     if (!MK_PER_PHASE) bar = xcd_barrier_post((unsigned*)(F.ctl + CW_BAR), F.MISC + 8, F.wave);
     const int lo = ARGP()->ph_lo, hi = ARGP()->ph_hi;
+    constexpr int IDLE1 = (MT / 256) * (N_IN_E / 256) - 2 * 256, IDLE4 = (MT / 256) * (N_FF / 256) - 5 * 256;
+    const bool defer_w = (F.G == 256) && lo == 0 && hi == N_PHASES;
 #define IN(k) (lo <= (k) && (k) < hi)
 #define SEAM(k) do { if (IN(k) && IN((k) + 1)) xcd_barrier(bar); } while (0)
 #define TAIL_PHASE(EPI, Aoff, Boff, KK, NCP, ...) do { CArgs* A_ = ARGP(); unsigned char* ws = A_->ws; (void)ws; static_assert(tg::L_BYTES <= RING_BYTES, "tail LDS"); \
@@ -1199,13 +1373,21 @@
         pg8::Gemm g{(const bf16*)(ws + (Aoff)), (const bf16*)(ws + (Boff)), (MM), (NN), (KK)}; pg8::StaticOrder S; S.init((MM), (NN), F.G, (int)blockIdx.x); \
         pg8::EPI E{__VA_ARGS__}; if constexpr (pg8::EPI::ROWSCALE) pg8::prefetch_rowscale(F.lds + RING_OFF, (const float*)(ws + WS_STATS), S, F.tid_(), F.wave); \
         pg8::gemm_phase<pg8::EPI, pg8::StaticOrder, true, true>(F.lds + RING_OFF, g, S, E, F.wave); } while (0)
+#define GEMM_PHASE_SLAB2(EPI, Aoff, Boff, NN, KK, ...) do { CArgs* A_ = ARGP(); unsigned char* ws = A_->ws; (void)ws; static_assert(MP / 256 * 16 == MS && pg8::EPI::ROWSCALE && MP / 256 * ((NN) / 256) <= 4 * 256, "slab"); \
+        pg8::Gemm g{(const bf16*)(ws + (Aoff)), (const bf16*)(ws + (Boff)), MP, (NN), (KK)}; pg8::StaticOrder S; S.init(MP, (NN), F.G, (int)blockIdx.x); \
+        pg8::EPI E{__VA_ARGS__}; pg8::prefetch_rowscale(F.lds + RING_OFF, (const float*)(ws + WS_STATS), S, F.tid_(), F.wave); \
+        pg8::gemm_phase<pg8::EPI, pg8::StaticOrder, true, true, 2>(F.lds + RING_OFF, g, S, E, F.wave); } while (0)
+#define GEMM_PHASE_SLAB(EPI, Aoff, Boff, KK, ...) do { CArgs* A_ = ARGP(); unsigned char* ws = A_->ws; (void)ws; static_assert(MP / 256 * 16 == MS && !pg8::EPI::ROWSCALE, "slab"); \
+        pg8::Gemm g{(const bf16*)(ws + (Aoff)), (const bf16*)(ws + (Boff)), MP, DM, (KK)}; pg8::StaticOrder S; S.init(MP, DM, F.G, (int)blockIdx.x); \
+        pg8::EPI E{__VA_ARGS__}; pg8::gemm_phase<pg8::EPI, pg8::StaticOrder, true, true, 1>(F.lds + RING_OFF, g, S, E, F.wave); } while (0)
 
     if (IN(0)) {
 #ifndef NO_P0
-        p0_prologue(F, *ARGP());
+        p0_prologue(F, *ARGP(), defer_w);
 #endif
     } SEAM(0);
-    if (IN(1)) GEMM_PHASE(EpiInEven, MT, WS_XN, WS_WE_IN, N_IN_E, DM, ws, A_->out, F.lds + RING_OFF); SEAM(1);
+    if (IN(1)) { GEMM_PHASE(EpiInEven, MT, WS_XN, WS_WE_IN, N_IN_E, DM, ws, A_->out, F.lds + RING_OFF);
+        if (defer_w && (int)blockIdx.x >= IDLE1) p0_weights<1>(F, *ARGP(), true, ((int)blockIdx.x - IDLE1) * NWAVES + F.wave, (256 - IDLE1) * NWAVES); } SEAM(1);
     if (IN(2)) {
 #ifndef NO_CONV
         conv_phase(F, *ARGP());
@@ -1215,23 +1397,20 @@
         attn_dual_phase(F);
 #endif
     } SEAM(2);
-    if (IN(3)) { GEMM_PHASE(EpiResM, MP, WS_AB, WS_WE_OUT, DM, DM, ws, (const float*)nullptr, (const float*)nullptr);
-        TAIL_PHASE(TailResM, WS_AB, WS_WE_OUT, DM, 16, ws, (const float*)nullptr); } SEAM(3);
-    if (IN(4)) GEMM_PHASE(EpiFfn, MT, WS_XN, WS_WF_IN, N_FF, DM, ws, F.lds + RING_OFF); SEAM(4);
-    if (IN(5)) { GEMM_PHASE(EpiResM, MP, WS_ACT, WS_WF_OUT, DM, FFN, ws, (const float*)nullptr, (const float*)nullptr);
-        TAIL_PHASE(TailResM, WS_ACT, WS_WF_OUT, FFN, 16, ws, (const float*)nullptr); } SEAM(5);
-    if (IN(6)) { GEMM_PHASE(EpiInOdd, MP, WS_XN, WS_WO_IN, N_IN_O, DM, ws, F.lds + RING_OFF);
-        TAIL_PHASE(TailInOdd, WS_XN, WS_WO_IN, DM, 32, ws); } SEAM(6);
+    if (IN(3)) GEMM_PHASE_SLAB(EpiResM, WS_AB, WS_WE_OUT, DM, ws, (const float*)nullptr, (const float*)nullptr); SEAM(3);
+    if (IN(4)) { GEMM_PHASE(EpiFfn, MT, WS_XN, WS_WF_IN, N_FF, DM, ws, F.lds + RING_OFF);
+        if (defer_w && (int)blockIdx.x >= IDLE4) p0_weights<2>(F, *ARGP(), true, ((int)blockIdx.x - IDLE4) * NWAVES + F.wave, (256 - IDLE4) * NWAVES); } SEAM(4);
+    if (IN(5)) GEMM_PHASE_SLAB(EpiResM, WS_ACT, WS_WF_OUT, FFN, ws, (const float*)nullptr, (const float*)nullptr); SEAM(5);
+    if (IN(6)) GEMM_PHASE_SLAB2(EpiInOdd, WS_XN, WS_WO_IN, N_IN_O, DM, ws, F.lds + RING_OFF); SEAM(6);
     if (IN(7)) {
 #ifndef NO_ODD
         mix_odd_phase(F, *ARGP());
 #endif
     } SEAM(7);
-    if (IN(8)) { GEMM_PHASE(EpiResM, MP, WS_CDD, WS_WO_OUT, DM, DM, ws, (const float*)nullptr, (const float*)nullptr);
-        TAIL_PHASE(TailResM, WS_CDD, WS_WO_OUT, DM, 16, ws, (const float*)nullptr); } SEAM(8);
-    if (IN(9)) GEMM_PHASE(EpiFfn, MT, WS_XN, WS_WF_IN + 11 * MiB, N_FF, DM, ws, F.lds + RING_OFF); SEAM(9);
-    if (IN(10)) { GEMM_PHASE(EpiResM, MP, WS_ACT, WS_WF_OUT + 6 * MiB, DM, FFN, ws, (const float*)nullptr, (const float*)nullptr);
-        TAIL_PHASE(TailResM, WS_ACT, WS_WF_OUT + 6 * MiB, FFN, 16, ws, (const float*)nullptr); } SEAM(10);
+    if (IN(8)) GEMM_PHASE_SLAB(EpiResM, WS_CDD, WS_WO_OUT, DM, ws, (const float*)nullptr, (const float*)nullptr); SEAM(8);
+    if (IN(9)) { GEMM_PHASE(EpiFfn, MT, WS_XN, WS_WF_IN + 11 * MiB, N_FF, DM, ws, F.lds + RING_OFF);
+        if (defer_w && (int)blockIdx.x >= IDLE4) p0_weights<3>(F, *ARGP(), true, ((int)blockIdx.x - IDLE4) * NWAVES + F.wave, (256 - IDLE4) * NWAVES); } SEAM(9);
+    if (IN(10)) GEMM_PHASE_SLAB(EpiResM, WS_ACT, WS_WF_OUT + 6 * MiB, FFN, ws, (const float*)nullptr, (const float*)nullptr); SEAM(10);
     if (IN(11)) final_norm_phase(F, *ARGP());
 
 
@@ -1239,6 +1418,8 @@
 #undef SEAM
 #undef GEMM_PHASE
 #undef TAIL_PHASE
+#undef GEMM_PHASE_SLAB
+#undef GEMM_PHASE_SLAB2
 #undef ARGP
 }
 
```

Result: faster. 1.052 ms (median of 2 runs) (-9.7%).
